# Kernel tuning notes

Hardware: AMD Instinct MI355X
Metric: run time of the kernel (lower is better)

## Reference

```python
"""Two-layer hybrid decoder trunk (YOCO-style dual path), adaLN-conditioned.

Layer 0 (mixer A): pre-RMSNorm + adaLN -> short gated convolution
    y = W_out( B * conv_w3( C * (W_in x) ) ), with a causal depthwise width-3 conv,
    followed by a squared-ReLU MLP sub-layer.
Shared K/V: computed once from the residual stream after the last A layer
    (RMSNorm + adaLN shift/scale -> one combined projection that yields the K/V of
    all three NSA branches; compressed keys/values come from an MLP over
    overlapping blocks; keys get per-head RMS norm).
Layer 1 (mixer B): pre-RMSNorm + adaLN -> native sparse attention with
    compressed-block, gathered top-k selected-block and sliding-window branches,
    combined by learned sigmoid gates, then a squared-ReLU MLP sub-layer.
Every sub-layer: x <- x + gate(c) * f(rmsnorm(x) * (1 + scale(c)) + shift(c)).
No positional encoding (NoPE); everything is causal.

Inputs: x (BATCH, SEQ, D_MODEL), c (BATCH, D_MODEL), plus parameters.
Output: (BATCH, SEQ, D_MODEL).
"""
import jax, jax.numpy as jnp
from jax import lax
import numpy as np

D_MODEL = 1024
BATCH = 8
SEQ = 2048
DEPTH = 2

N_A_LAYERS = DEPTH // 2
N_B_LAYERS = DEPTH - N_A_LAYERS
CONV_WIDTH = 3
D_FF = 4 * D_MODEL
HEAD_DIM = 64
N_HEADS = D_MODEL // HEAD_DIM
N_KV_GROUPS = 4
HEADS_PER_GROUP = N_HEADS // N_KV_GROUPS
N_BRANCH = 3
CMP_BLOCK = 32
CMP_STRIDE = 16
CMP_HIDDEN = 4 * HEAD_DIM
SEL_BLOCK = 64
N_SEL = 16
WINDOW = 512
Q_BLOCK = 64
EPS = 1e-6
NEG = -1e30
BIG = 1e30


def rms_norm(x, gain):
    xf = x.astype(jnp.float32)
    y = xf * lax.rsqrt(jnp.mean(xf * xf, axis=-1, keepdims=True) + EPS)
    return (y * gain.astype(jnp.float32)).astype(x.dtype)


def modulate(h, shift, scale):
    return h * (1 + scale[:, None, :]) + shift[:, None, :]


def masked_softmax(s, mask):
    s = jnp.where(mask, s.astype(jnp.float32), NEG)
    p = jnp.where(mask, jnp.exp(s - jnp.max(s, axis=-1, keepdims=True)), 0.0)
    return p / jnp.maximum(jnp.sum(p, axis=-1, keepdims=True), 1e-30)


def short_conv_mixer(h, w_in, conv_w, w_out):
    gate_b, gate_c, u = jnp.split(h @ w_in, 3, axis=-1)
    v = gate_c * u
    v = lax.conv_general_dilated(
        v, conv_w[:, None, :], window_strides=(1,),
        padding=[(CONV_WIDTH - 1, 0)],
        dimension_numbers=("NWC", "WIO", "NWC"),
        feature_group_count=v.shape[-1])
    return (gate_b * v) @ w_out


def squared_relu_mlp(h, w1, w2):
    return jnp.square(jax.nn.relu(h @ w1)) @ w2


def n_compressed(seq):
    return (seq - CMP_BLOCK) // CMP_STRIDE + 1


def cmp_to_sel_matrix(seq):
    n_cmp, n_sel = n_compressed(seq), seq // SEL_BLOCK
    c0 = np.arange(n_cmp)[:, None] * CMP_STRIDE
    s0 = np.arange(n_sel)[None, :] * SEL_BLOCK
    ov = np.minimum(c0 + CMP_BLOCK, s0 + SEL_BLOCK) - np.maximum(c0, s0)
    return (np.clip(ov, 0, None) / CMP_BLOCK).astype(np.float32)


def shared_kv(h, w_kv, k_gain, cmp_pe, cmp_w1, cmp_w2):
    B, S, _ = h.shape
    kv = (h @ w_kv).reshape(B, S, 2 * N_BRANCH, N_KV_GROUPS, HEAD_DIM)
    kv = kv.transpose(2, 0, 3, 1, 4)
    kc_raw, vc_raw, ks, vs, kw, vw = kv[0], kv[1], kv[2], kv[3], kv[4], kv[5]
    n_cmp = n_compressed(S)
    idx = np.arange(n_cmp)[:, None] * CMP_STRIDE + np.arange(CMP_BLOCK)[None, :]

    def compress(t, pe, w1, w2):
        blk = t[:, :, idx, :] + pe
        blk = blk.reshape(B, N_KV_GROUPS, n_cmp, CMP_BLOCK * HEAD_DIM)
        return jax.nn.gelu(blk @ w1) @ w2

    kc = rms_norm(compress(kc_raw, cmp_pe[0], cmp_w1[0], cmp_w2[0]), k_gain[0])
    vc = compress(vc_raw, cmp_pe[1], cmp_w1[1], cmp_w2[1])
    ks = rms_norm(ks, k_gain[1])
    kw = rms_norm(kw, k_gain[2])
    pad = ((0, 0), (0, 0), (WINDOW, 0), (0, 0))
    return kc, vc, ks, vs, jnp.pad(kw, pad), jnp.pad(vw, pad)


def nsa_attention(h, w_qg, q_gain, w_o, kc, vc, ks, vs, kw, vw):
    B, S, _ = h.shape
    G, Hg = N_KV_GROUPS, HEADS_PER_GROUP
    qg = h @ w_qg
    q = qg[..., :N_HEADS * HEAD_DIM].reshape(B, S, N_HEADS, HEAD_DIM)
    q = rms_norm(q, q_gain) * (HEAD_DIM ** -0.5)
    q = q.reshape(B, S, G, Hg, HEAD_DIM).transpose(0, 2, 3, 1, 4)
    gates = jax.nn.sigmoid(qg[..., N_HEADS * HEAD_DIM:].astype(jnp.float32))
    gates = gates.reshape(B, S, G, Hg, N_BRANCH).transpose(0, 2, 3, 1, 4)

    n_cmp = kc.shape[2]
    n_sel = S // SEL_BLOCK
    n_top = min(N_SEL, n_sel)
    cmp_map = jnp.asarray(cmp_to_sel_matrix(S))
    cmp_end = jnp.arange(n_cmp) * CMP_STRIDE + CMP_BLOCK - 1
    sel_ids = jnp.arange(n_sel)
    b_ix = jnp.arange(B)[:, None, None, None]
    g_ix = jnp.arange(G)[None, :, None, None]

    def query_block(s0):
        qb = lax.dynamic_slice_in_dim(q, s0, Q_BLOCK, axis=3)
        gb = lax.dynamic_slice_in_dim(gates, s0, Q_BLOCK, axis=3)
        t = s0 + jnp.arange(Q_BLOCK)
        sc = jnp.einsum("bgkqd,bgnd->bgkqn", qb, kc)
        p_cmp = masked_softmax(sc, cmp_end[None, :] <= t[:, None])
        o_cmp = jnp.einsum("bgkqn,bgnd->bgkqd", p_cmp.astype(vc.dtype), vc)
        imp = jnp.einsum("bgkqn,nj->bgqj", p_cmp, cmp_map)
        cur = t[:, None] // SEL_BLOCK
        forced = (sel_ids[None] == 0) | (sel_ids[None] == cur) | (sel_ids[None] == cur - 1)
        causal = sel_ids[None] * SEL_BLOCK <= t[:, None]
        score = jnp.where(forced, BIG, jnp.where(causal, imp, NEG))
        _, top = lax.top_k(score, n_top)
        tok = (top[..., None] * SEL_BLOCK + jnp.arange(SEL_BLOCK)).reshape(
            B, G, Q_BLOCK, n_top * SEL_BLOCK)
        k_sel = ks[b_ix, g_ix, tok]
        v_sel = vs[b_ix, g_ix, tok]
        ss = jnp.einsum("bgkqd,bgqmd->bgkqm", qb, k_sel)
        p_sel = masked_softmax(ss, (tok <= t[:, None])[:, :, None])
        o_sel = jnp.einsum("bgkqm,bgqmd->bgkqd", p_sel.astype(v_sel.dtype), v_sel)
        k_win = lax.dynamic_slice_in_dim(kw, s0, WINDOW + Q_BLOCK, axis=2)
        v_win = lax.dynamic_slice_in_dim(vw, s0, WINDOW + Q_BLOCK, axis=2)
        kpos = s0 - WINDOW + jnp.arange(WINDOW + Q_BLOCK)
        wmask = ((kpos[None] <= t[:, None]) & (kpos[None] > t[:, None] - WINDOW)
                 & (kpos[None] >= 0))
        sw = jnp.einsum("bgkqd,bgnd->bgkqn", qb, k_win)
        p_win = masked_softmax(sw, wmask)
        o_win = jnp.einsum("bgkqn,bgnd->bgkqd", p_win.astype(v_win.dtype), v_win)
        o = gb[..., 0:1] * o_cmp + gb[..., 1:2] * o_sel + gb[..., 2:3] * o_win
        return o.astype(qb.dtype)

    starts = jnp.arange(S // Q_BLOCK) * Q_BLOCK
    out = lax.map(query_block, starts)
    out = out.transpose(1, 0, 4, 2, 3, 5).reshape(B, S, N_HEADS * HEAD_DIM)
    return out @ w_o


def setup_inputs(seed: int = 0) -> dict:
    key = jax.random.key(seed)
    ks = jax.random.split(key, 24)
    D, G = D_MODEL, N_KV_GROUPS
    nrm = jax.random.normal
    f32 = jnp.float32
    return {
        "x": nrm(ks[0], (BATCH, SEQ, D), f32),
        "c": nrm(ks[1], (BATCH, D), f32),
        "norm_gain": 1.0 + 0.1 * nrm(ks[2], (DEPTH, 2, D), f32),
        "w_ada": 0.5 * D ** -0.5 * nrm(ks[3], (DEPTH, D, 6 * D), f32),
        "b_ada": 0.01 * nrm(ks[4], (DEPTH, 6 * D), f32),
        "w_a_in": D ** -0.5 * nrm(ks[5], (N_A_LAYERS, D, 3 * D), f32),
        "conv_w": CONV_WIDTH ** -0.5 * nrm(ks[6], (N_A_LAYERS, CONV_WIDTH, D), f32),
        "w_a_out": D ** -0.5 * nrm(ks[7], (N_A_LAYERS, D, D), f32),
        "w_qg": D ** -0.5 * nrm(ks[8], (N_B_LAYERS, D, N_HEADS * HEAD_DIM + N_BRANCH * N_HEADS), f32),
        "q_gain": 1.0 + 0.1 * nrm(ks[9], (N_B_LAYERS, HEAD_DIM), f32),
        "w_o": (N_HEADS * HEAD_DIM) ** -0.5 * nrm(ks[10], (N_B_LAYERS, N_HEADS * HEAD_DIM, D), f32),
        "kv_norm_gain": 1.0 + 0.1 * nrm(ks[11], (D,), f32),
        "w_ada_kv": 0.5 * D ** -0.5 * nrm(ks[12], (D, 2 * D), f32),
        "b_ada_kv": 0.01 * nrm(ks[13], (2 * D,), f32),
        "w_kv": D ** -0.5 * nrm(ks[14], (D, 2 * N_BRANCH * G * HEAD_DIM), f32),
        "k_gain": 1.0 + 0.1 * nrm(ks[15], (N_BRANCH, HEAD_DIM), f32),
        "cmp_pe": 0.2 * nrm(ks[16], (2, CMP_BLOCK, HEAD_DIM), f32),
        "cmp_w1": (CMP_BLOCK * HEAD_DIM) ** -0.5 * nrm(ks[17], (2, CMP_BLOCK * HEAD_DIM, CMP_HIDDEN), f32),
        "cmp_w2": CMP_HIDDEN ** -0.5 * nrm(ks[18], (2, CMP_HIDDEN, HEAD_DIM), f32),
        "w_mlp1": D ** -0.5 * nrm(ks[19], (DEPTH, D, D_FF), f32),
        "w_mlp2": D_FF ** -0.5 * nrm(ks[20], (DEPTH, D_FF, D), f32),
    }


def reference(x, c, norm_gain, w_ada, b_ada, w_a_in, conv_w, w_a_out, w_qg, q_gain, w_o,
              kv_norm_gain, w_ada_kv, b_ada_kv, w_kv, k_gain, cmp_pe, cmp_w1, cmp_w2,
              w_mlp1, w_mlp2):
    c_act = jax.nn.silu(c)
    kvs = None
    for i in range(DEPTH):
        mod = c_act @ w_ada[i] + b_ada[i]
        sh1, sc1, g1, sh2, sc2, g2 = jnp.split(mod, 6, axis=-1)
        if i == N_A_LAYERS:
            sh_kv, sc_kv = jnp.split(c_act @ w_ada_kv + b_ada_kv, 2, axis=-1)
            h_kv = modulate(rms_norm(x, kv_norm_gain), sh_kv, sc_kv)
            kvs = shared_kv(h_kv, w_kv, k_gain, cmp_pe, cmp_w1, cmp_w2)
        h = modulate(rms_norm(x, norm_gain[i, 0]), sh1, sc1)
        if i < N_A_LAYERS:
            mix = short_conv_mixer(h, w_a_in[i], conv_w[i], w_a_out[i])
        else:
            j = i - N_A_LAYERS
            mix = nsa_attention(h, w_qg[j], q_gain[j], w_o[j], *kvs)
        x = x + g1[:, None, :] * mix
        h = modulate(rms_norm(x, norm_gain[i, 1]), sh2, sc2)
        x = x + g2[:, None, :] * squared_relu_mlp(h, w_mlp1[i], w_mlp2[i])
    return x
```

## Files before the change

kernel.hip:

```cpp
#include <hip/hip_runtime.h>
#include <cstdio>
#include <cstdint>
#include <cmath>

#ifndef MK_N_LAUNCHES
#define MK_N_LAUNCHES 1
#endif
constexpr int N_PHASES = 13;

#define LAS __attribute__((address_space(3)))
typedef unsigned short bf16_t;
typedef short bf16x8 __attribute__((ext_vector_type(8)));
typedef short s16x4 __attribute__((ext_vector_type(4)));
typedef float f32x2 __attribute__((ext_vector_type(2)));
typedef float f32x4 __attribute__((ext_vector_type(4)));
typedef float f32x16 __attribute__((ext_vector_type(16)));
typedef unsigned u32x4 __attribute__((ext_vector_type(4)));
typedef unsigned u32x2 __attribute__((ext_vector_type(2)));
typedef __bf16 bf16x2_t __attribute__((ext_vector_type(2)));

constexpr int BATCH = 8, SEQ = 2048, DM = 1024, FF = 4096, M_TOK = BATCH * SEQ;
constexpr int NKVQ = 2816;
constexpr float EPS = 1e-6f;
constexpr float QSCALE = 0.125f * 1.4426950408889634f;

constexpr size_t MiB = 1u << 20;
constexpr size_t WS_ZERO = 0, ZERO_BYTES = 1 * MiB;
constexpr size_t WS_MOD0 = 0, WS_MOD1 = 196608, WS_MODKV = 393216;
constexpr size_t WS_SS1 = 524288, WS_SS2 = 589824, WS_SS3 = 655360;
constexpr size_t WS_BAR = 786432;
constexpr size_t WS_BM1L0 = 1 * MiB, WS_BM1L1 = WS_BM1L0 + 131072, WS_BKVQ = WS_BM1L1 + 131072, WS_PEB = WS_BKVQ + 131072, WS_WC2 = WS_PEB + 4096;
constexpr size_t WS_WAIN = 2 * MiB, WS_WAOUT = 8 * MiB, WS_WM1 = 10 * MiB  , WS_WM2 = 26 * MiB  , WS_WKVQ = 42 * MiB, WS_WO = 48 * MiB, WS_WC1 = 50 * MiB;
constexpr size_t WS_R = 56 * MiB;
constexpr size_t SLAB = 16 * MiB;
constexpr size_t SO_GB = 0, SO_V = 4 * MiB, SO_Y = 8 * MiB;
constexpr size_t WS_H = WS_R;
constexpr size_t SO_Q = 0, SO_KV = 4 * MiB  , SO_O = 10 * MiB, SO_GATES = 14 * MiB  , SO_KC = 14 * MiB + 512 * 1024  , SO_VC = SO_KC + 65536;
constexpr size_t WS_A1 = 184 * MiB, WS_A2 = 216 * MiB, WS_END = 248 * MiB;

constexpr int LDS_BYTES = 147456;
constexpr int NWAVES = 8;

__device__ __forceinline__ unsigned cvtpk(float lo, float hi) { f32x2 v = {lo, hi}; bf16x2_t b = __builtin_convertvector(v, bf16x2_t); return __builtin_bit_cast(unsigned, b); }
__device__ __forceinline__ float bf_lo(unsigned u) { return __builtin_bit_cast(float, u << 16); }
__device__ __forceinline__ float bf_hi(unsigned u) { return __builtin_bit_cast(float, u & 0xffff0000u); }
__device__ __forceinline__ float wave_sum(float v) {
#pragma unroll
    for (int o = 1; o < 64; o <<= 1) v += __shfl_xor(v, o);
    return v;
}
#define LDS_WAIT() asm volatile("s_waitcnt lgkmcnt(0)" ::: "memory")
#define LAUNDER(x) asm volatile("" : "+v"(x))

namespace pg8 {
constexpr int BM = 256, BK = 64, HALF = 128, HTB = HALF * BK * 2, STAGE_BYTES = 8 * HTB, NXCD = 8, WGM = 8, VEC_LDS = 131072;
__host__ __device__ __forceinline__ int lds_byte(int r, int c) { const int st = (r >> 4) * 2 + (c >> 5), rr = r & 15, cc = c & 31, ob = rr * 64 + cc * 2; return st * 1024 + (ob ^ (((ob >> 9) & 1) << 5)); }
__host__ __device__ __forceinline__ void stage_rc(int b, int& R, int& C) { const int st = b / 1024, sb = b % 1024, swz = sb ^ (((sb >> 9) & 1) << 5); R = (st >> 1) * 16 + swz / 64; C = (st & 1) * 32 + (swz % 64) / 2; }
__host__ __device__ __forceinline__ int perm32(int rho) { const int n = rho >> 4, i = rho & 15; return 8 * (i >> 2) + 4 * n + (i & 3); }

struct Unit { int pm, pn; };
struct Gemm { const bf16_t* A; const bf16_t* A2; int pn_split; const bf16_t* Bt; int M, N, K; size_t abatch; };

struct StaticOrder {
    int nM, nN, nwg, G, c, ain;
    __device__ __forceinline__ void init(int M, int N, int G_, int c_) { nM = M / BM; nN = N / BM; nwg = nM * nN; G = G_; c = c_; ain = 0; }
    __device__ __forceinline__ void init_ain(int G_, int c_) { init(M_TOK, 3072, G_, c_); ain = 1; }
    __device__ __forceinline__ bool next(int i, Unit& u) const {
        if (ain) { if (i >= 3) return false; const int x = c & 7, rk = c >> 3, p = rk >> 3; u.pm = 8 * x + (rk & 7); u.pn = (i == 2) ? p : 4 + 2 * p + i; return true; }
        const long L = (long)i * G + c; if (L >= nwg) return false;
        int wgid = (int)L; { const int q = nwg / NXCD, r = nwg % NXCD, xcd = wgid % NXCD, off = wgid / NXCD; wgid = (xcd < r ? xcd * (q + 1) : r * (q + 1) + (xcd - r) * q) + off; }
        const int nig = WGM * nN, gid = wgid / nig, fm = gid * WGM, gsz = (nM - fm) < WGM ? (nM - fm) : WGM;
        u.pm = fm + ((wgid % nig) % gsz); u.pn = (wgid % nig) / gsz; return true;
    }
};

template <class Epi>
__device__ __forceinline__ void gemm_phase(LAS unsigned char* lds, const Gemm g, const StaticOrder& S, const Epi& E) {
    const int tid = threadIdx.x, wid = __builtin_amdgcn_readfirstlane(tid >> 6), lane = tid & 63, wr = wid >> 2, wc = wid & 3, fr = lane & 15, fq = lane >> 4;
    const int K = g.K, nt = K / BK;
    unsigned voffA[2], voffB[2];
#pragma unroll
    for (int i = 0; i < 2; ++i) { int R, C; stage_rc(tid * 16 + i * 8192, R, C); const int Rb = Epi::PERM ? ((R & ~31) + perm32(R & 31)) : R;
        voffA[i] = (unsigned)(R * K + C) * 2u; voffB[i] = (unsigned)(Rb * K + C) * 2u; }
    const size_t kstep = (size_t)(BK * 2);
    const size_t hstep = (size_t)HALF * K * 2;
    const size_t tstep = 2 * hstep;
    const unsigned ldsw = (unsigned)wid * 1024u;
    const int aoff = lds_byte(wr * 64 + fr, fq * 8), boff = lds_byte(wc * 32 + fr, fq * 8);
#define PG8_SA(b, h) (((b) * 2 + (h)) * HTB)
#define PG8_SB(b, h) ((4 + (b) * 2 + (h)) * HTB)
#define PG8_STAGE(bufoff, gbase, voff) do { _Pragma("unroll") for (int _i = 0; _i < 2; ++_i) \
        __builtin_amdgcn_global_load_lds((const unsigned*)((const char*)(gbase) + (voff)[_i]), (LAS unsigned*)(lds + (bufoff) + ldsw + _i * 8192), 16, 0, 0); } while (0)
#define PG8_LDA(dst, b, h) do { _Pragma("unroll") for (int m = 0; m < 4; ++m) _Pragma("unroll") for (int k = 0; k < 2; ++k) dst[m][k] = *(const LAS bf16x8*)(lds + PG8_SA(b, h) + aoff + m * 2048 + k * 1024); } while (0)
#define PG8_LDB(dst, b, h) do { _Pragma("unroll") for (int n = 0; n < 2; ++n) _Pragma("unroll") for (int k = 0; k < 2; ++k) dst[n][k] = *(const LAS bf16x8*)(lds + PG8_SB(b, h) + boff + n * 2048 + k * 1024); } while (0)
#define PG8_MMA(ai, bj, At, Bt) do { __builtin_amdgcn_s_setprio(1); _Pragma("unroll") for (int m = 0; m < 4; ++m) _Pragma("unroll") for (int n = 0; n < 2; ++n) _Pragma("unroll") for (int k = 0; k < 2; ++k) \
        acc[ai][bj][m][n] = __builtin_amdgcn_mfma_f32_16x16x32_bf16(Bt[n][k], At[m][k], acc[ai][bj][m][n], 0, 0, 0); __builtin_amdgcn_s_setprio(0); } while (0)
#define PG8_WAIT_V(n) asm volatile("s_waitcnt vmcnt(" #n ")" ::: "memory")
#define PG8_WAIT_L(n) asm volatile("s_waitcnt lgkmcnt(" #n ")" ::: "memory")
#define PG8_BAR __builtin_amdgcn_s_barrier()
#define PG8_SCHED __builtin_amdgcn_sched_barrier(0)
#define PG8_ABASE(u) ((const char*)((u).pn < g.pn_split ? g.A : g.A2) + (size_t)((u).pm >> 3) * g.abatch + (size_t)((u).pm & 7) * tstep)
    Unit cur, nxt; int ui = 0;
    if (!S.next(0, cur)) return;
    f32x4 acc[2][2][4][2];
#pragma unroll
    for (int a = 0; a < 2; ++a)
#pragma unroll
        for (int b = 0; b < 2; ++b)
#pragma unroll
            for (int m = 0; m < 4; ++m)
#pragma unroll
                for (int n = 0; n < 2; ++n) acc[a][b][m][n] = (f32x4){0.f, 0.f, 0.f, 0.f};
    bf16x8 At[4][2], B0[2][2], B1[2][2];
    const char* cA = PG8_ABASE(cur); const char* cB = (const char*)g.Bt + (size_t)cur.pn * tstep;
#define PG8_VEC(u, slot) do { if (Epi::HAS_VEC && wid == 0) { \
        __builtin_amdgcn_global_load_lds((const unsigned*)(E.vec_rows(u) + 4 * lane), (LAS unsigned*)(lds + VEC_LDS + (slot) * 2048), 16, 0, 0); \
        __builtin_amdgcn_global_load_lds((const unsigned*)(E.vec_cols(u) + 4 * lane), (LAS unsigned*)(lds + VEC_LDS + (slot) * 2048 + 1024), 16, 0, 0); } } while (0)
    PG8_VEC(cur, 0);
    PG8_STAGE(PG8_SB(0, 0), cB, voffB); PG8_STAGE(PG8_SB(0, 1), cB + hstep, voffB); PG8_STAGE(PG8_SA(0, 0), cA, voffA); PG8_STAGE(PG8_SA(0, 1), cA + hstep, voffA);
    if (wr == 1) PG8_BAR;
    PG8_WAIT_V(2); PG8_BAR;
    PG8_STAGE(PG8_SB(1, 0), cB + kstep, voffB); PG8_STAGE(PG8_SA(1, 0), cA + kstep, voffA); PG8_STAGE(PG8_SB(1, 1), cB + hstep + kstep, voffB);
    PG8_WAIT_V(6); PG8_BAR;
    for (;;) {
        const bool has_next = S.next(ui + 1, nxt);
        const char* nA = has_next ? PG8_ABASE(nxt) : cA; const char* nB = has_next ? (const char*)g.Bt + (size_t)nxt.pn * tstep : cB;
        for (int t = 0; t < nt; t += 2) {
            const bool last = (t == nt - 2);
            const char* a1 = cA + (size_t)(t + 1) * kstep;
            const char* a2 = last ? nA : cA + (size_t)(t + 2) * kstep; const char* b2 = last ? nB : cB + (size_t)(t + 2) * kstep;
            const char* a3 = a2 + kstep; const char* b3 = b2 + kstep;
            PG8_LDB(B0, 0, 0); PG8_LDB(B1, 0, 1); PG8_SCHED; PG8_LDA(At, 0, 0); PG8_STAGE(PG8_SA(1, 1), a1 + hstep, voffA);
            PG8_WAIT_V(8); PG8_WAIT_L(0); PG8_BAR; PG8_MMA(0, 0, At, B0); PG8_MMA(0, 1, At, B1); PG8_BAR; PG8_SCHED;
            PG8_LDA(At, 0, 1); PG8_STAGE(PG8_SB(0, 0), b2, voffB); PG8_STAGE(PG8_SB(0, 1), b2 + hstep, voffB); PG8_STAGE(PG8_SA(0, 0), a2, voffA);
            PG8_WAIT_V(8); PG8_WAIT_L(0); PG8_BAR; PG8_MMA(1, 0, At, B0); PG8_MMA(1, 1, At, B1); PG8_BAR; PG8_SCHED;
            PG8_LDB(B0, 1, 0); PG8_LDB(B1, 1, 1); PG8_SCHED; PG8_LDA(At, 1, 0); PG8_STAGE(PG8_SA(0, 1), a2 + hstep, voffA);
            PG8_WAIT_V(8); PG8_WAIT_L(0); PG8_BAR; PG8_MMA(0, 0, At, B0); PG8_MMA(0, 1, At, B1); PG8_BAR; PG8_SCHED;
            PG8_LDA(At, 1, 1); PG8_STAGE(PG8_SB(1, 0), b3, voffB); PG8_STAGE(PG8_SB(1, 1), b3 + hstep, voffB); PG8_STAGE(PG8_SA(1, 0), a3, voffA);
            PG8_WAIT_V(8); PG8_WAIT_L(0); PG8_BAR; PG8_MMA(1, 0, At, B0); PG8_MMA(1, 1, At, B1); PG8_BAR; PG8_SCHED;
        }
        if (wr == 0) PG8_BAR;
        E(acc, cur, wr, wc, fr, fq, ui & 1);
        if (!has_next) break;
        PG8_VEC(nxt, (ui + 1) & 1);
#pragma unroll
        for (int a = 0; a < 2; ++a)
#pragma unroll
            for (int b = 0; b < 2; ++b)
#pragma unroll
                for (int m = 0; m < 4; ++m)
#pragma unroll
                    for (int n = 0; n < 2; ++n) acc[a][b][m][n] = (f32x4){0.f, 0.f, 0.f, 0.f};
        cur = nxt; cA = nA; cB = nB; ++ui;
        if (wr == 1) PG8_BAR;
    }
    PG8_WAIT_V(0);
    PG8_BAR;
#undef PG8_SA
#undef PG8_SB
#undef PG8_STAGE
#undef PG8_LDA
#undef PG8_LDB
#undef PG8_MMA
#undef PG8_WAIT_V
#undef PG8_WAIT_L
#undef PG8_BAR
#undef PG8_SCHED
#undef PG8_ABASE
#undef PG8_VEC
}

typedef f32x4 Acc[2][2][4][2];

struct EpiAin {
    static constexpr bool PERM = true, HAS_VEC = false;
    __device__ __forceinline__ const float* vec_rows(const Unit&) const { return nullptr; } __device__ __forceinline__ const float* vec_cols(const Unit&) const { return nullptr; }
    static constexpr bool HAS_PRE = false; struct Pre {};
    unsigned char* slab0;
    const float* conv_w;
    LAS unsigned char* lds;
    __device__ __forceinline__ void operator()(const Acc& acc, const Unit& u, int wr, int wc, int fr, int fq, int vslot) const {
        const int rip0 = wr * 64 + fr;
        const int row0 = (u.pm & 7) * BM + rip0;
        unsigned char* slab = slab0 + (size_t)(u.pm >> 3) * SLAB;
        bf16_t* V = (bf16_t*)(slab + SO_V);
        if (u.pn < 4) {
            bf16_t* Y = (bf16_t*)(slab + SO_Y); bf16_t* GBH = (bf16_t*)(slab + SO_GB) + (size_t)(u.pm & 7) * 2 * DM;
            const int col0 = u.pn * BM + wc * 32 + 8 * fq;
            {
                const int lane_ = threadIdx.x & 63, wid_ = __builtin_amdgcn_readfirstlane(threadIdx.x >> 6);
                asm volatile("s_waitcnt vmcnt(0)\n\ts_barrier" ::: "memory");
                const bf16_t* gsrc = V + ((size_t)((u.pm & 7) * BM) + 32 * wid_) * DM + u.pn * BM;
                const int rl_ = lane_ >> 5, cp_ = lane_ & 31;
                unsigned vo_[4];
#pragma unroll
                for (int k = 0; k < 4; ++k) vo_[k] = (unsigned)(rl_ * DM + ((cp_ ^ (((2 * k + rl_) & 7) << 2)) << 3));
#pragma unroll
                for (int i = 0; i < 16; ++i)
                    __builtin_amdgcn_global_load_lds((const unsigned*)((gsrc + (size_t)(2 * i) * DM) + vo_[i & 3]), (LAS unsigned*)(lds + (32 * wid_ + 2 * i) * 512), 16, 0, 0);
                asm volatile("s_waitcnt vmcnt(0)\n\ts_barrier" ::: "memory");
            }
            const LAS unsigned char* ldr = lds + rip0 * 512;
            int sw_[3];
#pragma unroll
            for (int k = 0; k < 3; ++k) sw_[k] = ((fr - k) & 7) << 2;
#pragma unroll
            for (int bj = 0; bj < 2; ++bj) { const int cw = col0 + bj * HALF; const int ch = 16 * bj + 4 * wc + fq;
                f32x4 w0[2], w1[2], w2[2];
#pragma unroll
                for (int n = 0; n < 2; ++n) { w0[n] = *(const f32x4*)(conv_w + cw + 4 * n); w1[n] = *(const f32x4*)(conv_w + DM + cw + 4 * n); w2[n] = *(const f32x4*)(conv_w + 2 * DM + cw + 4 * n); }
#pragma unroll
                for (int ai = 0; ai < 2; ++ai)
#pragma unroll
                    for (int m = 0; m < 4; ++m) { const int rip = rip0 + ai * HALF + m * 16;
                        const f32x4 g0 = acc[ai][bj][m][0], g1 = acc[ai][bj][m][1];
                        u32x4 w;
                        if (rip >= 2) {
                            const LAS unsigned char* rp = ldr + (ai * HALF + m * 16) * 512;
                            const u32x4 a = *(const LAS u32x4*)(rp + ((ch ^ sw_[0]) << 4)), b1 = *(const LAS u32x4*)(rp - 512 + ((ch ^ sw_[1]) << 4)), b2 = *(const LAS u32x4*)(rp - 1024 + ((ch ^ sw_[2]) << 4));
                            const f32x4 v0a = (f32x4){bf_lo(a.x), bf_hi(a.x), bf_lo(a.y), bf_hi(a.y)}, v0b = (f32x4){bf_lo(a.z), bf_hi(a.z), bf_lo(a.w), bf_hi(a.w)};
                            const f32x4 v1a = (f32x4){bf_lo(b1.x), bf_hi(b1.x), bf_lo(b1.y), bf_hi(b1.y)}, v1b = (f32x4){bf_lo(b1.z), bf_hi(b1.z), bf_lo(b1.w), bf_hi(b1.w)};
                            const f32x4 v2a = (f32x4){bf_lo(b2.x), bf_hi(b2.x), bf_lo(b2.y), bf_hi(b2.y)}, v2b = (f32x4){bf_lo(b2.z), bf_hi(b2.z), bf_lo(b2.w), bf_hi(b2.w)};
                            const f32x4 ya = g0 * (w2[0] * v0a + w1[0] * v1a + w0[0] * v2a), yb = g1 * (w2[1] * v0b + w1[1] * v1b + w0[1] * v2b);
                            w.x = cvtpk(ya[0], ya[1]); w.y = cvtpk(ya[2], ya[3]); w.z = cvtpk(yb[0], yb[1]); w.w = cvtpk(yb[2], yb[3]);
                            *(u32x4*)(Y + (size_t)(row0 + ai * HALF + m * 16) * DM + cw) = w;
                        } else {
                            w.x = cvtpk(g0[0], g0[1]); w.y = cvtpk(g0[2], g0[3]); w.z = cvtpk(g1[0], g1[1]); w.w = cvtpk(g1[2], g1[3]);
                            *(u32x4*)(GBH + (size_t)rip * DM + cw) = w;
                        } }
            }
        } else {
            const int col0 = (u.pn - 4) * HALF + wc * 32 + 8 * fq;
#pragma unroll
            for (int ai = 0; ai < 2; ++ai)
#pragma unroll
                for (int m = 0; m < 4; ++m) { bf16_t* rowp = V + (size_t)(row0 + ai * HALF + m * 16) * DM + col0;
                    const f32x4 v0 = acc[ai][0][m][0] * acc[ai][1][m][0], v1 = acc[ai][0][m][1] * acc[ai][1][m][1];
                    u32x4 w; w.x = cvtpk(v0[0], v0[1]); w.y = cvtpk(v0[2], v0[3]); w.z = cvtpk(v1[0], v1[1]); w.w = cvtpk(v1[2], v1[3]);
                    *(u32x4*)rowp = w; }
        }
    }
};

constexpr int RES_AUX = 2;
template <int NA, int INM, int OUTM> struct EpiRes {
    static constexpr bool PERM = true, HAS_VEC = false;
    __device__ __forceinline__ const float* vec_rows(const Unit&) const { return nullptr; } __device__ __forceinline__ const float* vec_cols(const Unit&) const { return nullptr; }
    const void* xin; void* xout; const float* gate; int gate_stride;
    const float* gain0; const float* sc0; int sc0_stride; bf16_t* A0;
    const float* gain1; const float* sc1; int sc1_stride; bf16_t* A1;
    float* sumsq;
    const float* gain_in; const float* sc_in; int sc_in_stride;
    LAS unsigned char* lds = nullptr;
    __device__ __forceinline__ void operator()(const Acc& acc, const Unit& u, int wr, int wc, int fr, int fq, int vslot) const {
        constexpr bool IN16 = INM != 0;
        const int b = u.pm >> 3;
        const int row0 = u.pm * BM + wr * 64 + fr, col0 = u.pn * BM + wc * 32 + 8 * fq;
        const size_t tbase = (size_t)u.pm * BM * DM + (size_t)u.pn * BM;
        const unsigned loff = (unsigned)((wr * 64 + fr) * DM + wc * 32 + 8 * fq);
        f32x4 gv[2][2], a0[2][2], a1[2][2], ia[2][2];
        constexpr int NH = IN16 ? 1 : 2, ROWB = IN16 ? 512 : 1024;
        const int lane_ = threadIdx.x & 63, wid_ = __builtin_amdgcn_readfirstlane(threadIdx.x >> 6);
        asm volatile("s_waitcnt vmcnt(0)\n\ts_barrier" ::: "memory");
#pragma unroll
        for (int hh = 0; hh < NH; ++hh) {
            if (hh > 0) asm volatile("s_waitcnt lgkmcnt(0)\n\ts_barrier" ::: "memory");
            if constexpr (IN16) {
                const bf16_t* gsrc = (const bf16_t*)xin + tbase + (size_t)(32 * wid_) * DM;
                const int rl_ = lane_ >> 5, cp_ = lane_ & 31;
                unsigned vo_[4];
#pragma unroll
                for (int k = 0; k < 4; ++k) vo_[k] = (unsigned)(rl_ * DM + ((cp_ ^ (((2 * k + rl_) & 7) << 2)) << 3));
#pragma unroll
                for (int i = 0; i < 16; ++i)
                    __builtin_amdgcn_global_load_lds((const unsigned*)((gsrc + (size_t)(2 * i) * DM) + vo_[i & 3]), (LAS unsigned*)(lds + (32 * wid_ + 2 * i) * 512), 16, 0, RES_AUX);
            } else {
                const float* gsrc = (const float*)xin + tbase + (size_t)(hh * HALF + 16 * wid_) * DM;
#pragma unroll 2
                for (int i = 0; i < 16; ++i)
                    __builtin_amdgcn_global_load_lds((const unsigned*)((gsrc + (size_t)i * DM) + (unsigned)((lane_ ^ i) << 2)), (LAS unsigned*)(lds + (16 * wid_ + i) * 1024), 16, 0, RES_AUX);
            }
            if (hh == 0) {
#pragma unroll
                for (int bj = 0; bj < 2; ++bj)
#pragma unroll
                    for (int n = 0; n < 2; ++n) { const int c = col0 + bj * HALF + 4 * n;
                        gv[bj][n] = *(const f32x4*)(gate + (size_t)b * gate_stride + c);
                        if (NA >= 1) a0[bj][n] = *(const f32x4*)(gain0 + c) * (*(const f32x4*)(sc0 + (size_t)b * sc0_stride + c) + 1.0f);
                        if (NA >= 2) a1[bj][n] = *(const f32x4*)(gain1 + c) * (*(const f32x4*)(sc1 + (size_t)b * sc1_stride + c) + 1.0f);
                        if (INM == 2) { const f32x4 t = *(const f32x4*)(gain_in + c) * (*(const f32x4*)(sc_in + (size_t)b * sc_in_stride + c) + 1.0f); ia[bj][n] = (f32x4){1.0f / t[0], 1.0f / t[1], 1.0f / t[2], 1.0f / t[3]}; } }
            }
            asm volatile("s_waitcnt vmcnt(0)\n\ts_barrier" ::: "memory");
            const LAS unsigned char* ldr = lds + (wr * 64 + fr) * ROWB;
#pragma unroll
            for (int qq = 0; qq < 8 / NH; ++qq) { const int q = hh * (8 / NH) + qq, ai = q >> 2, m = q & 3; const int row = row0 + ai * HALF + m * 16; const size_t off = tbase + (size_t)((ai * HALF + m * 16) * DM); float ss = 0.f;
#pragma unroll
                for (int bj = 0; bj < 2; ++bj) { const size_t o = off + bj * HALF;
                    f32x4 x0, x1;
                    if constexpr (IN16) { const u32x4 w = *(const LAS u32x4*)(ldr + (ai * HALF + m * 16) * 512 + (((16 * bj + 4 * wc + fq) ^ ((fr & 7) << 2)) << 4));
                        x0 = (f32x4){bf_lo(w.x), bf_hi(w.x), bf_lo(w.y), bf_hi(w.y)}; x1 = (f32x4){bf_lo(w.z), bf_hi(w.z), bf_lo(w.w), bf_hi(w.w)}; }
                    else { const int c0_ = 32 * bj + 8 * wc + 2 * fq; x0 = *(const LAS f32x4*)(ldr + (m * 16) * 1024 + ((c0_ ^ fr) << 4)); x1 = *(const LAS f32x4*)(ldr + (m * 16) * 1024 + (((c0_ + 1) ^ fr) << 4)); }
                    if (INM == 2) { x0 = x0 * ia[bj][0]; x1 = x1 * ia[bj][1]; }
                    x0 = x0 + gv[bj][0] * acc[ai][bj][m][0]; x1 = x1 + gv[bj][1] * acc[ai][bj][m][1];
                    if (OUTM == 0) {
                        f32x4 s0 = x0, s1 = x1;
#pragma unroll
                        for (int e = 0; e < 4; ++e) { auto rr = __builtin_amdgcn_permlane16_swap(__float_as_uint(s0[e]), __float_as_uint(s1[e]), false, false);
                            rr = __builtin_amdgcn_permlane32_swap(rr[0], rr[1], false, false); s0[e] = __uint_as_float(rr[0]); s1[e] = __uint_as_float(rr[1]); }
                        const int adj0 = -4 * fq, adj1 = 16 - 4 * fq;
                        *(f32x4*)(((float*)xout + o) + (loff + adj0)) = s0; *(f32x4*)(((float*)xout + o) + (loff + adj1)) = s1; }
                    if (NA >= 1) { ss += ((x0[0] * x0[0] + x0[1] * x0[1]) + (x0[2] * x0[2] + x0[3] * x0[3])) + ((x1[0] * x1[0] + x1[1] * x1[1]) + (x1[2] * x1[2] + x1[3] * x1[3]));
                        const f32x4 t0 = x0 * a0[bj][0], t1 = x1 * a0[bj][1]; u32x4 w; w.x = cvtpk(t0[0], t0[1]); w.y = cvtpk(t0[2], t0[3]); w.z = cvtpk(t1[0], t1[1]); w.w = cvtpk(t1[2], t1[3]); *(u32x4*)((A0 + o) + loff) = w; }
                    if (NA >= 2) { const f32x4 t0 = x0 * a1[bj][0], t1 = x1 * a1[bj][1]; u32x4 w; w.x = cvtpk(t0[0], t0[1]); w.y = cvtpk(t0[2], t0[3]); w.z = cvtpk(t1[0], t1[1]); w.w = cvtpk(t1[2], t1[3]); *(u32x4*)((A1 + o) + loff) = w; } }
                if (NA >= 1) { ss += __shfl_xor(ss, 16); ss += __shfl_xor(ss, 32); if (fq == 0) unsafeAtomicAdd(sumsq + row, ss); } }
        }
    }
};

struct EpiMlp1 {
    static constexpr bool PERM = true, HAS_VEC = true;
    bf16_t* H; const float* bias; const float* sumsq; LAS unsigned char* lds;
    __device__ __forceinline__ const float* vec_rows(const Unit& u) const { return sumsq + (size_t)u.pm * BM; }
    __device__ __forceinline__ const float* vec_cols(const Unit& u) const { return bias + (size_t)(u.pm >> 3) * FF + (size_t)u.pn * BM; }
    __device__ __forceinline__ void operator()(const Acc& acc, const Unit& u, int wr, int wc, int fr, int fq, int vslot) const {
        const int row0 = u.pm * BM + wr * 64 + fr, col0 = u.pn * BM + wc * 32 + 8 * fq;
        const LAS float* lv = (const LAS float*)(lds + VEC_LDS + vslot * 2048);
        f32x4 bv[2][2];
#pragma unroll
        for (int bj = 0; bj < 2; ++bj)
#pragma unroll
            for (int n = 0; n < 2; ++n) bv[bj][n] = *(const LAS f32x4*)(lv + 256 + bj * HALF + wc * 32 + 8 * fq + 4 * n);
        float ssv[8];
#pragma unroll
        for (int q = 0; q < 8; ++q) ssv[q] = lv[wr * 64 + fr + (q >> 2) * HALF + (q & 3) * 16];
        asm volatile("" : "+v"(ssv[0]), "+v"(ssv[1]), "+v"(ssv[2]), "+v"(ssv[3]), "+v"(ssv[4]), "+v"(ssv[5]), "+v"(ssv[6]), "+v"(ssv[7]));
#pragma unroll
        for (int ai = 0; ai < 2; ++ai)
#pragma unroll
            for (int m = 0; m < 4; ++m) { const int row = row0 + ai * HALF + m * 16; const float rs = rsqrtf(ssv[ai * 4 + m] * (1.0f / DM) + EPS);
                bf16_t* rowp = H + (size_t)row * FF + col0;
#pragma unroll
                for (int bj = 0; bj < 2; ++bj) { f32x4 v0 = acc[ai][bj][m][0] * rs + bv[bj][0], v1 = acc[ai][bj][m][1] * rs + bv[bj][1];
#pragma unroll
                    for (int e = 0; e < 4; ++e) { const float r0 = fmaxf(v0[e], 0.f), r1 = fmaxf(v1[e], 0.f); v0[e] = r0 * r0; v1[e] = r1 * r1; }
                    u32x4 w; w.x = cvtpk(v0[0], v0[1]); w.y = cvtpk(v0[2], v0[3]); w.z = cvtpk(v1[0], v1[1]); w.w = cvtpk(v1[2], v1[3]);
                    *(u32x4*)(rowp + bj * HALF) = w; } }
    }
};

struct EpiKVQ {
    static constexpr bool PERM = true, HAS_VEC = true;
    unsigned char* slab0; const float* bias; const float* sumsq; const float* k_gain; const float* q_gain; LAS unsigned char* lds;
    __device__ __forceinline__ const float* vec_rows(const Unit& u) const { return sumsq + (size_t)u.pm * BM; }
    __device__ __forceinline__ const float* vec_cols(const Unit& u) const { return bias + (size_t)(u.pm >> 3) * NKVQ + (size_t)u.pn * BM; }
    __device__ __forceinline__ void operator()(const Acc& acc, const Unit& u, int wr, int wc, int fr, int fq, int vslot) const {
        const int b = u.pm >> 3, pn = u.pn;
        const int row0 = u.pm * BM + wr * 64 + fr;
        unsigned char* slab = slab0 + (size_t)b * SLAB;
        bf16_t* KV = (bf16_t*)(slab + SO_KV); bf16_t* Q = (bf16_t*)(slab + SO_Q); float* gates = (float*)(slab + SO_GATES);
        const LAS float* lv = (const LAS float*)(lds + VEC_LDS + vslot * 2048);
        f32x4 bv[2][2];
#pragma unroll
        for (int bj = 0; bj < 2; ++bj)
#pragma unroll
            for (int n = 0; n < 2; ++n) bv[bj][n] = *(const LAS f32x4*)(lv + 256 + bj * HALF + wc * 32 + 8 * fq + 4 * n);
        float ssv[8];
#pragma unroll
        for (int q = 0; q < 8; ++q) ssv[q] = lv[wr * 64 + fr + (q >> 2) * HALF + (q & 3) * 16];
        asm volatile("" : "+v"(ssv[0]), "+v"(ssv[1]), "+v"(ssv[2]), "+v"(ssv[3]), "+v"(ssv[4]), "+v"(ssv[5]), "+v"(ssv[6]), "+v"(ssv[7]));
        if (pn == 10) {
            if (wc < 2) {
#pragma unroll
                for (int ai = 0; ai < 2; ++ai)
#pragma unroll
                    for (int m = 0; m < 4; ++m) { const int row = row0 + ai * HALF + m * 16; const float rs = rsqrtf(ssv[ai * 4 + m] * (1.0f / DM) + EPS);
#pragma unroll
                        for (int n = 0; n < 2; ++n) { const int c = wc * 32 + 8 * fq + 4 * n;
                            if (c < 48) { const f32x4 v = acc[ai][0][m][n] * rs + bv[0][n]; f32x4 o;
#pragma unroll
                                for (int e = 0; e < 4; ++e) o[e] = 1.0f / (1.0f + __expf(-v[e]));
                                *(f32x4*)(gates + (size_t)(row & (SEQ - 1)) * 48 + c) = o; } } }
            }
            return;
        }
        const bool is_q = pn >= 6;
        const bool do_norm = is_q || pn == 2 || pn == 4;
        f32x4 gn[2][2];
        { const float* gp = is_q ? q_gain : (k_gain + (pn == 2 ? 64 : 128)); const float sc = is_q ? QSCALE : 1.0f;
#pragma unroll
          for (int bj = 0; bj < 2; ++bj)
#pragma unroll
              for (int n = 0; n < 2; ++n) gn[bj][n] = do_norm ? *(const f32x4*)(gp + 32 * bj + 8 * fq + 4 * n) * sc : (f32x4){1.f, 1.f, 1.f, 1.f}; }
#pragma unroll
        for (int ai = 0; ai < 2; ++ai)
#pragma unroll
            for (int m = 0; m < 4; ++m) { const int row = row0 + ai * HALF + m * 16; const float rs = rsqrtf(ssv[ai * 4 + m] * (1.0f / DM) + EPS);
                f32x4 v[2][2]; float ss = 0.f;
#pragma unroll
                for (int bj = 0; bj < 2; ++bj)
#pragma unroll
                    for (int n = 0; n < 2; ++n) { v[bj][n] = acc[ai][bj][m][n] * rs + bv[bj][n]; const f32x4 t = v[bj][n]; ss += (t[0] * t[0] + t[1] * t[1]) + (t[2] * t[2] + t[3] * t[3]); }
                float hs = 1.0f;
                if (do_norm) { ss += __shfl_xor(ss, 16); ss += __shfl_xor(ss, 32); hs = rsqrtf(ss * (1.0f / 64.0f) + EPS); }
                bf16_t* rowp;
                if (is_q) rowp = Q + (size_t)(row & (SEQ - 1)) * DM + ((pn - 6) * 4 + wc) * 64 + 8 * fq;
                else rowp = KV + ((size_t)(pn * 4 + wc) * SEQ + (row & (SEQ - 1))) * 64 + 8 * fq;
#pragma unroll
                for (int bj = 0; bj < 2; ++bj) { const f32x4 v0 = v[bj][0] * hs * gn[bj][0], v1 = v[bj][1] * hs * gn[bj][1];
                    u32x4 w; w.x = cvtpk(v0[0], v0[1]); w.y = cvtpk(v0[2], v0[3]); w.z = cvtpk(v1[0], v1[1]); w.w = cvtpk(v1[2], v1[3]);
                    *(u32x4*)(rowp + 32 * bj) = w; } }
    }
};
}

namespace att {
constexpr int SLOTB = 8192;
constexpr int L_K = 0, L_V = 3 * SLOTB, L_WS = 6 * SLOTB, L_SEL = L_WS + 4096, L_NIB = L_SEL + 256, L_SC = L_NIB + 768, L_IA = L_SC + 8704, L_IB = L_IA + 33792, L_END = L_IB + 33792, L_OST = L_IA;
static_assert(L_END <= 131072 && (L_IA % 16) == 0 && (L_SC % 16) == 0, "attention LDS map");
#define SBAR() __builtin_amdgcn_sched_barrier(0)
#define ATT_WAIT_BAR(N) asm volatile("s_waitcnt vmcnt(" #N ") lgkmcnt(0)\n\ts_barrier" ::: "memory")
__device__ __forceinline__ int crow(int r, int hi) { return (r & 3) + 8 * (r >> 2) + 4 * hi; }
__device__ __forceinline__ void glds16(const void* gsrc, unsigned lds_dst) { unsigned keep;
    asm volatile("s_mov_b32 %0, m0\n\ts_mov_b32 m0, %2\n\ts_nop 0\n\tglobal_load_lds_dwordx4 %1, off\n\ts_mov_b32 m0, %0" : "=&s"(keep) : "v"(gsrc), "s"(lds_dst) : "memory"); }

__device__ __forceinline__ void qkt_c(f32x16& p0, f32x16& p1, const LAS unsigned char* Kslot, const bf16x8* qr, const f32x16& ci, int r32, int hi) {
    const LAS unsigned char* kb = Kslot + hi * 1024 + r32 * 16;
    bf16x8 kf[8];
#pragma unroll
    for (int i = 0; i < 8; ++i) kf[i] = *(const LAS bf16x8*)(kb + (i >> 1) * 2048 + (i & 1) * 512);
    asm volatile("" : "+v"(kf[0]), "+v"(kf[1]), "+v"(kf[2]), "+v"(kf[3]), "+v"(kf[4]), "+v"(kf[5]), "+v"(kf[6]), "+v"(kf[7]));
    p0 = __builtin_amdgcn_mfma_f32_32x32x16_bf16(kf[0], qr[0], ci, 0, 0, 0); p1 = __builtin_amdgcn_mfma_f32_32x32x16_bf16(kf[1], qr[0], ci, 0, 0, 0);
#pragma unroll
    for (int d0 = 1; d0 < 4; ++d0) { p0 = __builtin_amdgcn_mfma_f32_32x32x16_bf16(kf[2 * d0], qr[d0], p0, 0, 0, 0); p1 = __builtin_amdgcn_mfma_f32_32x32x16_bf16(kf[2 * d0 + 1], qr[d0], p1, 0, 0, 0); }
}
__device__ __forceinline__ void qkt(f32x16& p0, f32x16& p1, const LAS unsigned char* Kslot, const bf16x8* qr, int r32, int hi) {
    const LAS unsigned char* kb = Kslot + hi * 1024 + r32 * 16;
    bf16x8 kf[8];
#pragma unroll
    for (int i = 0; i < 8; ++i) kf[i] = *(const LAS bf16x8*)(kb + (i >> 1) * 2048 + (i & 1) * 512);
    asm volatile("" : "+v"(kf[0]), "+v"(kf[1]), "+v"(kf[2]), "+v"(kf[3]), "+v"(kf[4]), "+v"(kf[5]), "+v"(kf[6]), "+v"(kf[7]));
    const f32x16 z = f32x16{};
    p0 = __builtin_amdgcn_mfma_f32_32x32x16_bf16(kf[0], qr[0], z, 0, 0, 0); p1 = __builtin_amdgcn_mfma_f32_32x32x16_bf16(kf[1], qr[0], z, 0, 0, 0);
#pragma unroll
    for (int d0 = 1; d0 < 4; ++d0) { p0 = __builtin_amdgcn_mfma_f32_32x32x16_bf16(kf[2 * d0], qr[d0], p0, 0, 0, 0); p1 = __builtin_amdgcn_mfma_f32_32x32x16_bf16(kf[2 * d0 + 1], qr[d0], p1, 0, 0, 0); }
}
__device__ __forceinline__ void range_mask(f32x16& p0, f32x16& p1, int lo, int hv, int hi) {
    const int lo2 = lo - 4 * hi, hv2 = hv - 4 * hi;
#pragma unroll
    for (int r = 0; r < 16; ++r) { const int kc = (r & 3) + 8 * (r >> 2); if (kc < lo2 || kc > hv2) p0[r] = -INFINITY; if (kc + 32 < lo2 || kc + 32 > hv2) p1[r] = -INFINITY; }
}
__device__ __forceinline__ float max3f(float a, float b, float c) { float r; asm("v_max3_f32 %0, %1, %2, %3" : "=v"(r) : "v"(a), "v"(b), "v"(c)); return r; }
__device__ __forceinline__ float max2f(float a, float b) { float r; asm("v_max_f32_e32 %0, %1, %2" : "=v"(r) : "v"(a), "v"(b)); return r; }
__device__ __forceinline__ float rowmax(const f32x16& p0, const f32x16& p1) {
    float a = max3f(p0[0], p0[1], p1[0]), b = max3f(p0[2], p0[3], p1[1]); a = max3f(a, p1[2], p1[3]);
#pragma unroll
    for (int r = 4; r < 16; r += 4) { a = max3f(a, p0[r], p0[r + 1]); b = max3f(b, p0[r + 2], p0[r + 3]); a = max3f(a, p1[r], p1[r + 1]); b = max3f(b, p1[r + 2], p1[r + 3]); }
    const float m = max2f(a, b);
    auto rr = __builtin_amdgcn_permlane32_swap(__float_as_uint(m), __float_as_uint(m), false, false);
    return max2f(__uint_as_float(rr[0]), __uint_as_float(rr[1]));
}
__device__ __forceinline__ float halfsum(float a) {
    auto rr = __builtin_amdgcn_permlane32_swap(__float_as_uint(a), __float_as_uint(a), false, false);
    return __uint_as_float(rr[0]) + __uint_as_float(rr[1]);
}
__device__ __forceinline__ void pv(f32x16* o, int vb, bf16x8 pa0, bf16x8 pa1, bf16x8 pa2, bf16x8 pa3) {
    s16x4 lo[8], hi4[8];
#pragma unroll
    for (int q = 0; q < 8; ++q) {
        asm volatile("ds_read_b64_tr_b16 %0,%1 offset:%c2" : "=&v"(lo[q]) : "v"(vb), "i"((q >> 2) * 4096 + (q & 3) * 1024) : "memory");
        asm volatile("ds_read_b64_tr_b16 %0,%1 offset:%c2" : "=&v"(hi4[q]) : "v"(vb), "i"((q >> 2) * 4096 + (q & 3) * 1024 + 512) : "memory"); }
    asm volatile("s_waitcnt lgkmcnt(0)" ::: "memory"); SBAR();
#define PK(k) (bf16x8){lo[k][0], lo[k][1], lo[k][2], lo[k][3], hi4[k][0], hi4[k][1], hi4[k][2], hi4[k][3]}
    o[0] = __builtin_amdgcn_mfma_f32_32x32x16_bf16(pa0, PK(0), o[0], 0, 0, 0);
    o[1] = __builtin_amdgcn_mfma_f32_32x32x16_bf16(pa0, PK(4), o[1], 0, 0, 0);
    o[0] = __builtin_amdgcn_mfma_f32_32x32x16_bf16(pa1, PK(1), o[0], 0, 0, 0);
    o[1] = __builtin_amdgcn_mfma_f32_32x32x16_bf16(pa1, PK(5), o[1], 0, 0, 0);
    o[0] = __builtin_amdgcn_mfma_f32_32x32x16_bf16(pa2, PK(2), o[0], 0, 0, 0);
    o[1] = __builtin_amdgcn_mfma_f32_32x32x16_bf16(pa2, PK(6), o[1], 0, 0, 0);
    o[0] = __builtin_amdgcn_mfma_f32_32x32x16_bf16(pa3, PK(3), o[0], 0, 0, 0);
    o[1] = __builtin_amdgcn_mfma_f32_32x32x16_bf16(pa3, PK(7), o[1], 0, 0, 0);
#undef PK
}
__device__ __forceinline__ bf16x8 pack8(const f32x16& p, int base) {
    u32x4 w; w.x = cvtpk(p[base], p[base + 1]); w.y = cvtpk(p[base + 2], p[base + 3]); w.z = cvtpk(p[base + 4], p[base + 5]); w.w = cvtpk(p[base + 6], p[base + 7]);
    return __builtin_bit_cast(bf16x8, w);
}
__device__ __forceinline__ void row_bcast(float v, float (&out)[16], LAS float* wsf, int r32, int hi) {
    if (hi == 0) wsf[r32] = v;
#pragma unroll
    for (int i = 0; i < 4; ++i) { const f32x4 t = *(const LAS f32x4*)(wsf + 8 * i + 4 * hi); out[4 * i] = t[0]; out[4 * i + 1] = t[1]; out[4 * i + 2] = t[2]; out[4 * i + 3] = t[3]; }
}

struct Ctx {
    int lane, r32, hi, wid, ql, qb; unsigned lds0; LAS unsigned char* shm; LAS float* wsf; int koff, voff; unsigned kdst, vdst; int vb0;
};
__device__ __forceinline__ void dma_k(const Ctx& c, const bf16_t* base, int tile, int slot) { glds16(base + (size_t)tile * 4096 + c.koff, (unsigned)__builtin_amdgcn_readfirstlane(c.kdst + slot * SLOTB)); }
__device__ __forceinline__ void dma_v(const Ctx& c, const bf16_t* base, int tile, int slot) { glds16(base + (size_t)tile * 4096 + c.voff, (unsigned)__builtin_amdgcn_readfirstlane(c.vdst + slot * SLOTB)); }

constexpr float THR = 8.0f;
struct BrState { float mhat, l; f32x16 negm; f32x16 o[2]; };
__device__ __forceinline__ void br_reset(BrState& st) { st.mhat = 0.f; st.l = 0.f; st.negm = f32x16{}; st.o[0] = f32x16{}; st.o[1] = f32x16{}; }
__device__ __forceinline__ void stream_step(const Ctx& c, int slot, const bf16x8* qr, bool row_on, bool use_range, int lo, int hv, bool first, BrState& st) {
    f32x16 p0, p1;
    if (__any(!row_on)) { f32x16 ci;
#pragma unroll
        for (int r = 0; r < 16; ++r) ci[r] = row_on ? st.negm[r] : -INFINITY;
        qkt_c(p0, p1, c.shm + L_K + slot * SLOTB, qr, ci, c.r32, c.hi);
    } else qkt_c(p0, p1, c.shm + L_K + slot * SLOTB, qr, st.negm, c.r32, c.hi);
    if (use_range) range_mask(p0, p1, lo, hv, c.hi);
    const float rm = rowmax(p0, p1);
    if (first || __any(rm > THR)) {
        float dl = first ? rm : fmaxf(rm, 0.f);
        if (dl == -INFINITY) dl = 0.f;
        st.mhat += dl;
#pragma unroll
        for (int r = 0; r < 16; ++r) { p0[r] -= dl; p1[r] -= dl; st.negm[r] = -st.mhat; }
        if (!first) { const float f = __builtin_amdgcn_exp2f(-dl); st.l *= f; float al[16]; row_bcast(f, al, c.wsf, c.r32, c.hi);
#pragma unroll
            for (int r = 0; r < 16; ++r) { st.o[0][r] *= al[r]; st.o[1][r] *= al[r]; } }
    }
#pragma unroll
    for (int r = 0; r < 16; ++r) { p0[r] = __builtin_amdgcn_exp2f(p0[r]); p1[r] = __builtin_amdgcn_exp2f(p1[r]); }
    { const f32x16 sv = p0 + p1; st.l += ((sv[0] + sv[1]) + (sv[2] + sv[3])) + ((sv[4] + sv[5]) + (sv[6] + sv[7])) + ((sv[8] + sv[9]) + (sv[10] + sv[11])) + ((sv[12] + sv[13]) + (sv[14] + sv[15])); }
    pv(st.o, c.vb0 + slot * SLOTB, pack8(p0, 0), pack8(p0, 8), pack8(p1, 0), pack8(p1, 8));
}
struct Cursor { unsigned sm, wm; };
__device__ __forceinline__ int cur_pop(Cursor& k, int& br) {
    if (k.sm) { const int t = __builtin_ctz(k.sm); k.sm &= k.sm - 1u; br = 1; return t; }
    const int t = 31 - __builtin_clz(k.wm); k.wm &= ~(1u << t); br = 2; return t;
}

typedef __attribute__((address_space(3))) const char* lds_cptr;
typedef short v4i16_t __attribute__((ext_vector_type(4)));
__device__ __forceinline__ void kload8(bf16x8* kf, lds_cptr kp) {
    kf[0] = *(const LAS bf16x8*)(kp);        kf[1] = *(const LAS bf16x8*)(kp + 512);
    kf[2] = *(const LAS bf16x8*)(kp + 2048); kf[3] = *(const LAS bf16x8*)(kp + 2560);
    kf[4] = *(const LAS bf16x8*)(kp + 4096); kf[5] = *(const LAS bf16x8*)(kp + 4608);
    kf[6] = *(const LAS bf16x8*)(kp + 6144); kf[7] = *(const LAS bf16x8*)(kp + 6656);
}
__device__ __forceinline__ void kload2(bf16x8* kf, lds_cptr kp, int j) { kf[2 * j] = *(const LAS bf16x8*)(kp + j * 2048); kf[2 * j + 1] = *(const LAS bf16x8*)(kp + j * 2048 + 512); }
__device__ __forceinline__ s16x4 vtr(lds_cptr p) { return __builtin_bit_cast(s16x4, __builtin_amdgcn_ds_read_tr16_b64_v4i16((LAS v4i16_t*)p)); }
__device__ __forceinline__ float fadd_s(float a, float b) { float r; asm("v_add_f32_e32 %0, %1, %2" : "=v"(r) : "v"(a), "v"(b)); return r; }
__device__ __forceinline__ float fsub_s(float a, float b) { float r; asm("v_sub_f32_e32 %0, %1, %2" : "=v"(r) : "v"(a), "v"(b)); return r; }
template <int THRL>
__device__ __forceinline__ void sel_stream(const Ctx& c, const bf16_t* Kb, const bf16_t* Vb, const bf16x8* qr, unsigned msel, int qb, f32x16* o, float& l_out) {
  const int lane = c.lane, r32 = c.r32, hi = c.hi;
  LAS float* wsf = c.wsf;
  const lds_cptr shm3 = (lds_cptr)c.shm;
  const lds_cptr kp0 = shm3 + L_K + hi * 1024 + r32 * 16;
  const lds_cptr vp0 = shm3 + L_V + ((lane >> 4) & 1) * 32 + (lane & 3) * 8 + (4 * hi + ((lane & 15) >> 2)) * 64;
  const int NTr = qb + 1, NT = NTr < 4 ? 4 : ((NTr + 1) & ~1);
  #define WAIT_BAR(N) asm volatile("s_waitcnt vmcnt(" #N ") lgkmcnt(0)\n\ts_barrier":::"memory")
  #define TILE_OF(t) (((t) < NTr) ? (t) : qb)
  #define DMA_K(t, slotb) glds16(Kb + (size_t)TILE_OF(t) * 4096 + c.koff, (unsigned)__builtin_amdgcn_readfirstlane(c.kdst + (slotb)))
  #define DMA_V(t, slotb) glds16(Vb + (size_t)TILE_OF(t) * 4096 + c.voff, (unsigned)__builtin_amdgcn_readfirstlane(c.vdst + (slotb)))
  #define CMASK(P0, P1, t) do { const bool on_ = ((t) < NTr) && (((msel >> ((t) & 31)) & 1u) != 0u); \
      if (__any(!on_)) { const float ng_ = on_ ? 0.f : -INFINITY; _Pragma("unroll") for (int r = 0; r < 16; ++r) { P0[r] += ng_; P1[r] += ng_; } } \
      if ((t) == qb) range_mask(P0, P1, 0, c.ql, hi); } while (0)
  float mhat = 0.f, l_reg = 0.f; o[0] = f32x16{}; o[1] = f32x16{}; f32x16 negm = f32x16{}; asm volatile("" : "+v"(negm));
  bf16x8 kf[8];
  bool resc = false;
  #define START(P0,P1) do{ const float rm=rowmax(P0,P1); resc=false; \
    { const float dl=rm; mhat=fadd_s(mhat,dl); \
      _Pragma("unroll") for(int r=0;r<16;++r){P0[r]=fsub_s(P0[r],dl);P1[r]=fsub_s(P1[r],dl);} \
      _Pragma("unroll") for(int r=0;r<16;++r)negm[r]=-mhat; asm volatile("":"+v"(negm)); } \
    _Pragma("unroll") for(int r=0;r<16;++r)P0[r]=__builtin_amdgcn_exp2f(P0[r]); }while(0)
  #define RESC() do{ if(resc){ asm volatile("s_waitcnt lgkmcnt(0)":::"memory"); \
      _Pragma("unroll") for(int d_=0;d_<2;++d_) _Pragma("unroll") for(int r=0;r<16;++r)o[d_][r]*=wsf[crow(r,hi)]; } }while(0)
  f32x16 pA0,pA1,pB0,pB1;
  int sl_prev=SLOTB,sl_cur=2*SLOTB,sl_next=0;
  #define ROT() do{sl_prev=sl_cur;sl_cur=sl_next;sl_next=(sl_next==2*SLOTB)?0:sl_next+SLOTB;}while(0)
  DMA_K(1,0); DMA_K(2,SLOTB);
  { const f32x16 z = f32x16{}; qkt_c(pA0,pA1,c.shm+L_K+2*SLOTB,qr,z,r32,hi); }
  asm volatile("s_nop 15\n\ts_nop 7":"+v"(pA0),"+v"(pA1)); CMASK(pA0,pA1,0);
  START(pA0,pA1);
  _Pragma("unroll") for(int r=0;r<16;++r)pA1[r]=__builtin_amdgcn_exp2f(pA1[r]);
  WAIT_BAR(0);
  DMA_K(3,2*SLOTB);DMA_V(1,0);
  ROT();
  kload8(kf,kp0+sl_cur);
  WAIT_BAR(2);
  s16x4 vlo[8],vhi[8]; u32x4 pw0,pw1,pw2,pw3;
  #define PKW(P,B) cvtpk(P[B],P[B+1])
  #define PAF(k) __builtin_bit_cast(bf16x8,pw##k)
  #define VFR(i) (bf16x8){vlo[i][0],vlo[i][1],vlo[i][2],vlo[i][3],vhi[i][0],vhi[i][1],vhi[i][2],vhi[i][3]}
  #define PIN(x) asm volatile("":"+v"(x))
  #define MX3(a,b,c) __builtin_fmaxf(__builtin_fmaxf((a),(b)),(c))
  #define GAPA(MF,A0,A1,A2,A3,W0,W1,PW) do{ MF; sacc+=A0; sacc+=A1; sacc+=A2; sacc+=A3; PIN(sacc); W0; W1; PIN(PW); SBAR(); }while(0)
  #define EX(v) __builtin_amdgcn_exp2f(v)
  #define GAPB(MF,X,B) do{ MF; X[B]=EX(X[B]); X[B+1]=EX(X[B+1]); X[B+2]=EX(X[B+2]); X[B+3]=EX(X[B+3]); PIN(X); SBAR(); }while(0)
  #define VRD(i) do{ vlo[i]=vtr(vp_+(((i)>>2)*4096+((i)&3)*1024)); vhi[i]=vtr(vp_+(((i)>>2)*4096+((i)&3)*1024+512)); }while(0)
  #define KRD(G,j) do{ if(G){ kload2(kf,kp0+sl_next,j); SBAR(); } }while(0)
  #define STEP(C0,C1,P0,P1,t,GK,GV,GL) do{ SBAR(); \
    const lds_cptr vp_=vp0+sl_prev; \
    VRD(0); SBAR(); float sacc=(P0[0]+P0[1]); \
    GAPA(C0=__builtin_amdgcn_mfma_f32_32x32x16_bf16(kf[0],qr[0],negm,0,0,0), P0[2],P0[3],P0[4],P0[5],     pw0[0]=PKW(P0,0), pw0[1]=PKW(P0,2), pw0); \
    VRD(4); SBAR(); GAPA(C1=__builtin_amdgcn_mfma_f32_32x32x16_bf16(kf[1],qr[0],negm,0,0,0), P0[6],P0[7],P0[8],P0[9],     pw0[2]=PKW(P0,4), pw0[3]=PKW(P0,6), pw0); \
    VRD(1); SBAR(); GAPA(C0=__builtin_amdgcn_mfma_f32_32x32x16_bf16(kf[2],qr[1],C0,0,0,0),   P0[10],P0[11],P0[12],P0[13], pw1[0]=PKW(P0,8), pw1[1]=PKW(P0,10), pw1); \
    VRD(5); SBAR(); GAPA(C1=__builtin_amdgcn_mfma_f32_32x32x16_bf16(kf[3],qr[1],C1,0,0,0),   P0[14],P0[15],P1[0],P1[1],   pw1[2]=PKW(P0,12),pw1[3]=PKW(P0,14), pw1); \
    VRD(2); SBAR(); GAPA(C0=__builtin_amdgcn_mfma_f32_32x32x16_bf16(kf[4],qr[2],C0,0,0,0),   P1[2],P1[3],P1[4],P1[5],     pw2[0]=PKW(P1,0), pw2[1]=PKW(P1,2), pw2); \
    VRD(6); SBAR(); GAPA(C1=__builtin_amdgcn_mfma_f32_32x32x16_bf16(kf[5],qr[2],C1,0,0,0),   P1[6],P1[7],P1[8],P1[9],     pw2[2]=PKW(P1,4), pw2[3]=PKW(P1,6), pw2); \
    VRD(3); SBAR(); GAPA(C0=__builtin_amdgcn_mfma_f32_32x32x16_bf16(kf[6],qr[3],C0,0,0,0),   P1[10],P1[11],P1[12],P1[13], pw3[0]=PKW(P1,8), pw3[1]=PKW(P1,10), pw3); \
    VRD(7); SBAR(); GAPA(C1=__builtin_amdgcn_mfma_f32_32x32x16_bf16(kf[7],qr[3],C1,0,0,0),   P1[14],P1[15],0.f,0.f,       pw3[2]=PKW(P1,12),pw3[3]=PKW(P1,14), pw3); \
    l_reg+=sacc; \
    if(GK){DMA_K((t)+3,sl_cur);} if(GV){DMA_V((t)+1,sl_next);} \
    CMASK(C0,C1,t); \
    { float a=MX3(C0[0],C0[1],C1[0]),b=MX3(C0[2],C0[3],C1[1]); a=MX3(a,C1[2],C1[3]); \
      _Pragma("unroll") for(int r=4;r<16;r+=4){a=MX3(a,C0[r],C0[r+1]);b=MX3(b,C0[r+2],C0[r+3]);a=MX3(a,C1[r],C1[r+1]);b=MX3(b,C1[r+2],C1[r+3]);} \
      float rm=__builtin_fmaxf(a,b); { auto rr=__builtin_amdgcn_permlane32_swap(__float_as_uint(rm),__float_as_uint(rm),false,false); rm=__builtin_fmaxf(__uint_as_float(rr[0]),__uint_as_float(rr[1])); } \
      resc=false; \
      if(__builtin_expect(__any(rm>(float)THRL),0)){ const float dl=__builtin_fmaxf(rm,0.f); mhat+=dl; \
        _Pragma("unroll") for(int r=0;r<16;++r){C0[r]-=dl;C1[r]-=dl;} \
        _Pragma("unroll") for(int r=0;r<16;++r)negm[r]=-mhat; asm volatile("":"+v"(negm)); \
        const float f=__builtin_amdgcn_exp2f(-dl); l_reg*=f; if(hi==0)wsf[r32]=f; resc=true; } } \
    SBAR(); \
    GAPB(o[0]=__builtin_amdgcn_mfma_f32_32x32x16_bf16(PAF(0),VFR(0),o[0],0,0,0), C0,0); \
    GAPB(o[1]=__builtin_amdgcn_mfma_f32_32x32x16_bf16(PAF(0),VFR(4),o[1],0,0,0), C0,4); \
    KRD(GL,0); GAPB(o[0]=__builtin_amdgcn_mfma_f32_32x32x16_bf16(PAF(1),VFR(1),o[0],0,0,0), C0,8); \
    KRD(GL,1); GAPB(o[1]=__builtin_amdgcn_mfma_f32_32x32x16_bf16(PAF(1),VFR(5),o[1],0,0,0), C0,12); \
    KRD(GL,2); GAPB(o[0]=__builtin_amdgcn_mfma_f32_32x32x16_bf16(PAF(2),VFR(2),o[0],0,0,0), C1,0); \
    KRD(GL,3); GAPB(o[1]=__builtin_amdgcn_mfma_f32_32x32x16_bf16(PAF(2),VFR(6),o[1],0,0,0), C1,4); \
    GAPB(o[0]=__builtin_amdgcn_mfma_f32_32x32x16_bf16(PAF(3),VFR(3),o[0],0,0,0), C1,8); \
    GAPB(o[1]=__builtin_amdgcn_mfma_f32_32x32x16_bf16(PAF(3),VFR(7),o[1],0,0,0), C1,12); \
    }while(0)
  #define ENDW(tt) do{ if((tt)+3<NT){WAIT_BAR(2);} else if((tt)+2<NT){WAIT_BAR(1);} else {WAIT_BAR(0);} }while(0)
  int t=1;
  for(;t+1<NT;t+=2){
    STEP(pB0,pB1,pA0,pA1,t,(t+3<NT),(t+1<NT),(t+1<NT));       ENDW(t);   RESC(); ROT();
    STEP(pA0,pA1,pB0,pB1,t+1,(t+4<NT),(t+2<NT),(t+2<NT));     ENDW(t+1); RESC(); ROT();
  }
  STEP(pB0,pB1,pA0,pA1,NT-1,false,false,false); RESC();
  { float sacc=pB0[0]+pB0[1]; _Pragma("unroll") for(int r=2;r<16;++r)sacc+=pB0[r]; _Pragma("unroll") for(int r=0;r<16;++r)sacc+=pB1[r]; l_reg+=sacc;
    SBAR(); pv(o, c.vb0 + sl_cur, pack8(pB0,0), pack8(pB0,8), pack8(pB1,0), pack8(pB1,8)); }
  l_out = l_reg;
  asm volatile("s_waitcnt lgkmcnt(0)\n\ts_barrier":::"memory");
  #undef WAIT_BAR
  #undef TILE_OF
  #undef DMA_K
  #undef DMA_V
  #undef CMASK
  #undef START
  #undef RESC
  #undef ROT
  #undef PKW
  #undef PAF
  #undef VFR
  #undef PIN
  #undef MX3
  #undef GAPA
  #undef EX
  #undef GAPB
  #undef VRD
  #undef KRD
  #undef STEP
  #undef ENDW
}

__device__ __forceinline__ void attn_unit(int b, int g, int qb, unsigned char* slab, LAS unsigned char* shm) {
    const bf16_t* Q = (const bf16_t*)(slab + SO_Q); const bf16_t* KV = (const bf16_t*)(slab + SO_KV); const bf16_t* KC = (const bf16_t*)(slab + SO_KC); const bf16_t* VC = (const bf16_t*)(slab + SO_VC);
    const float* gates = (const float*)(slab + SO_GATES); bf16_t* O = (bf16_t*)(slab + SO_O);
    Ctx c;
    const int tid = threadIdx.x;
    c.lane = tid & 63; c.r32 = c.lane & 31; c.hi = c.lane >> 5; c.wid = __builtin_amdgcn_readfirstlane(tid >> 6);
    const int kh = c.wid >> 1, qh = c.wid & 1, head = g * 4 + kh;
    c.ql = qh * 32 + c.r32; c.qb = qb; c.shm = shm; c.lds0 = (unsigned)(size_t)shm;
    c.wsf = (LAS float*)(shm + L_WS) + c.wid * 128;
    c.koff = c.lane * 64 + c.wid * 8;
    c.voff = (16 * (c.wid & 3) + (c.lane >> 2)) * 64 + (c.wid >> 2) * 32 + (c.lane & 3) * 8;
    c.kdst = c.lds0 + L_K + c.wid * 1024; c.vdst = c.lds0 + L_V + c.wid * 1024;
    c.vb0 = (int)(c.lds0 + L_V) + ((c.lane >> 4) & 1) * 32 + (c.lane & 3) * 8 + (4 * c.hi + ((c.lane & 15) >> 2)) * 64;
    const int t = qb * 64 + c.ql;
    const size_t mrow = (size_t)t;
    const size_t bg = (size_t)g;
    const bf16_t* KSb = KV + ((size_t)2 * 4 + g) * (SEQ * 64);
    const bf16_t* VSb = KV + ((size_t)3 * 4 + g) * (SEQ * 64);
    const bf16_t* KWb = KV + ((size_t)4 * 4 + g) * (SEQ * 64);
    const bf16_t* VWb = KV + ((size_t)5 * 4 + g) * (SEQ * 64);
    const bf16_t* KCb = KC + bg * 8192; const bf16_t* VCb = VC + bg * 8192;
    dma_k(c, KCb, 0, 0); dma_k(c, KCb, 1, 1); dma_v(c, VCb, 0, 0); dma_v(c, VCb, 1, 1);
    dma_k(c, KSb, 0, 2); dma_v(c, VSb, 0, 2);
    bf16x8 qr[4];
    { const bf16_t* Qw = Q + mrow * DM + head * 64 + c.hi * 8;
#pragma unroll
      for (int d0 = 0; d0 < 4; ++d0) qr[d0] = *(const bf16x8*)(Qw + d0 * 16); }
    const float* gp = gates + mrow * 48 + head * 3;
    const float g0 = gp[0], g1 = gp[1], g2 = gp[2];
    f32x16 ot[2];
    f32x16 o[2];
    const bool two = qb >= 16;
    ATT_WAIT_BAR(2);
    {
        f32x16 a0, a1, b0, b1;
        qkt(a0, a1, shm + L_K, qr, c.r32, c.hi);
        const int nmax = (t >= 31) ? ((t - 31) >> 4) : -1;
        range_mask(a0, a1, 0, nmax, c.hi);
        float rm = rowmax(a0, a1);
        if (two) { qkt(b0, b1, shm + L_K + SLOTB, qr, c.r32, c.hi); range_mask(b0, b1, 0, nmax - 64, c.hi); rm = fmaxf(rm, rowmax(b0, b1)); }
        const float mu = (rm == -INFINITY) ? 0.f : rm;
        float s = 0.f;
#pragma unroll
        for (int r = 0; r < 16; ++r) { a0[r] = __builtin_amdgcn_exp2f(a0[r] - mu); a1[r] = __builtin_amdgcn_exp2f(a1[r] - mu); s += a0[r] + a1[r]; }
        if (two) {
#pragma unroll
            for (int r = 0; r < 16; ++r) { b0[r] = __builtin_amdgcn_exp2f(b0[r] - mu); b1[r] = __builtin_amdgcn_exp2f(b1[r] - mu); s += b0[r] + b1[r]; }
        }
        s = halfsum(s);
        const float inv = (s > 0.f) ? 1.0f / s : 0.f;
#pragma unroll
        for (int r = 0; r < 16; ++r) { a0[r] *= inv; a1[r] *= inv; }
        if (two) {
#pragma unroll
            for (int r = 0; r < 16; ++r) { b0[r] *= inv; b1[r] *= inv; }
            int qlx = c.ql; LAUNDER(qlx);
            LAS float* IA = (LAS float*)(shm + L_IA) + (kh * 64 + qlx) * 33;
            LAS float* IB = (LAS float*)(shm + L_IB) + (kh * 64 + qlx) * 33;
#pragma unroll
            for (int i = 0; i < 4; ++i) {
                const int j = 2 * i + c.hi;
                IA[j]      = a0[4 * i] + a0[4 * i + 1] + a0[4 * i + 2] + 0.5f * a0[4 * i + 3]; IB[j + 1]  = 0.5f * a0[4 * i + 3];
                IA[j + 8]  = a1[4 * i] + a1[4 * i + 1] + a1[4 * i + 2] + 0.5f * a1[4 * i + 3]; IB[j + 9]  = 0.5f * a1[4 * i + 3];
                IA[j + 16] = b0[4 * i] + b0[4 * i + 1] + b0[4 * i + 2] + 0.5f * b0[4 * i + 3]; IB[j + 17] = 0.5f * b0[4 * i + 3];
                IA[j + 24] = b1[4 * i] + b1[4 * i + 1] + b1[4 * i + 2] + 0.5f * b1[4 * i + 3]; IB[j + 25] = 0.5f * b1[4 * i + 3];
            }
        }
        o[0] = f32x16{}; o[1] = f32x16{};
        pv(o, c.vb0, pack8(a0, 0), pack8(a0, 8), pack8(a1, 0), pack8(a1, 8));
        if (two) pv(o, c.vb0 + SLOTB, pack8(b0, 0), pack8(b0, 8), pack8(b1, 0), pack8(b1, 8));
        float cf[16]; row_bcast(g0, cf, c.wsf, c.r32, c.hi);
#pragma unroll
        for (int r = 0; r < 16; ++r) { ot[0][r] = o[0][r] * cf[r]; ot[1][r] = o[1][r] * cf[r]; }
    }
    ATT_WAIT_BAR(0);
    LAS unsigned* SEL = (LAS unsigned*)(shm + L_SEL);
    if (two) {
        int q = tid & 63, jg = tid >> 6; LAUNDER(q); LAUNDER(jg);
        LAS float* SC = (LAS float*)(shm + L_SC);
        const LAS float* IA = (const LAS float*)(shm + L_IA); const LAS float* IB = (const LAS float*)(shm + L_IB);
#pragma unroll
        for (int jj = 0; jj < 4; ++jj) { const int j = 4 * jg + jj; float sc = 0.f;
#pragma unroll
            for (int k = 0; k < 4; ++k) { sc += IA[(k * 64 + q) * 33 + j]; if (j > 0) sc += IB[(k * 64 + q) * 33 + j]; }
            const bool forced = (j == 0) || (j == qb) || (j == qb - 1);
            SC[q * 33 + j] = forced ? 1e30f : ((j <= qb) ? sc : -1e30f); }
        ATT_WAIT_BAR(0);
        unsigned nib = 0u;
        float sj[4];
#pragma unroll
        for (int jj = 0; jj < 4; ++jj) sj[jj] = SC[q * 33 + 4 * jg + jj];
        int rank[4] = {0, 0, 0, 0};
        for (int i = 0; i < 32; ++i) { const float si = SC[q * 33 + i];
#pragma unroll
            for (int jj = 0; jj < 4; ++jj) { const int j = 4 * jg + jj; rank[jj] += (si > sj[jj] || (si == sj[jj] && i < j)) ? 1 : 0; } }
#pragma unroll
        for (int jj = 0; jj < 4; ++jj) nib |= (rank[jj] < 16 ? 1u : 0u) << jj;
        ((LAS unsigned char*)(shm + L_NIB))[q * 8 + jg] = (unsigned char)nib;
        ATT_WAIT_BAR(0);
        if (tid < 64) { unsigned mk = 0u; int tq = tid; LAUNDER(tq);
#pragma unroll
            for (int k = 0; k < 8; ++k) mk |= (unsigned)((LAS unsigned char*)(shm + L_NIB))[tq * 8 + k] << (4 * k);
            SEL[tq] = mk; }
        ATT_WAIT_BAR(0);
    } else {
        if (tid < 64) SEL[tid] = (1u << (qb + 1)) - 1u;
        ATT_WAIT_BAR(0);
    }
    int lnx = c.lane, qlx2 = c.ql; LAUNDER(lnx); LAUNDER(qlx2);
    LAS float* accp = (LAS float*)(shm + L_IA) + c.wid * 2048 + lnx;
#pragma unroll
    for (int r = 0; r < 16; ++r) { accp[r * 64] = ot[0][r]; accp[(16 + r) * 64] = ot[1][r]; }
    unsigned um = SEL[lnx];
#pragma unroll
    for (int sft = 1; sft < 64; sft <<= 1) um |= (unsigned)__shfl_xor((int)um, sft);
    um = (unsigned)__builtin_amdgcn_readfirstlane((int)um);
    um &= (qb == 31) ? 0xffffffffu : ((1u << (qb + 1)) - 1u);
    const unsigned msel = SEL[qlx2];
    (void)um;
    {
        float l_sel; f32x16 osel[2];
        sel_stream<8>(c, KSb, VSb, qr, msel, qb, osel, l_sel);
        const float lt = halfsum(l_sel);
        float cf[16]; row_bcast((lt > 0.f) ? g1 / lt : 0.f, cf, c.wsf, c.r32, c.hi);
#pragma unroll
        for (int r = 0; r < 16; ++r) { accp[r * 64] += osel[0][r] * cf[r]; accp[(16 + r) * 64] += osel[1][r] * cf[r]; }
    }
    {
        const int lo_t = qb >= 8 ? qb - 8 : 0, nw = qb - lo_t + 1;
        dma_k(c, KWb, qb, 0); dma_v(c, VWb, qb, 0);
        if (nw > 1) { dma_k(c, KWb, qb - 1, 1); dma_v(c, VWb, qb - 1, 1); }
        BrState st; br_reset(st);
        int slot = 0;
        for (int j = 0; j < nw; ++j) {
            if (j + 1 < nw) ATT_WAIT_BAR(2); else ATT_WAIT_BAR(0);
            if (j + 2 < nw) { const int ps = (slot == 0) ? 2 : slot - 1; dma_k(c, KWb, qb - j - 2, ps); dma_v(c, VWb, qb - j - 2, ps); }
            const int tc = qb - j;
            bool use_range = false; int lo = 0, hv = 63;
            if (j == 0) { use_range = true; hv = c.ql; }
            else if (tc == qb - 8) { use_range = true; lo = c.ql + 1; }
            stream_step(c, slot, qr, true, use_range, lo, hv, j == 0, st);
            slot = (slot == 2) ? 0 : slot + 1;
        }
        const float lt = halfsum(st.l);
        float cf[16]; row_bcast((lt > 0.f) ? g2 / lt : 0.f, cf, c.wsf, c.r32, c.hi);
#pragma unroll
        for (int r = 0; r < 16; ++r) { ot[0][r] = accp[r * 64] + st.o[0][r] * cf[r]; ot[1][r] = accp[(16 + r) * 64] + st.o[1][r] * cf[r]; }
        LDS_WAIT();
    }
    {
        LAS bf16_t* stg = (LAS bf16_t*)(shm + L_IA) + c.wid * 4096;
        int lny = c.lane; LAUNDER(lny);
        LAS bf16_t* stw = stg + ((lny >> 5) * 4) * 64 + (lny & 31);
#pragma unroll
        for (int r = 0; r < 16; ++r) { const int orow = (r & 3) + 8 * (r >> 2);
#pragma unroll
            for (int d0 = 0; d0 < 2; ++d0) stw[orow * 64 + d0 * 32] = (bf16_t)(cvtpk(ot[d0][r], 0.f) & 0xffffu); }
        LDS_WAIT();
        bf16_t* Ow = O + ((size_t)qb * 64 + qh * 32) * DM + head * 64;
#pragma unroll
        for (int i = 0; i < 4; ++i) { const int row = i * 8 + (lny >> 3), chn = lny & 7; const u32x4 v = *(const LAS u32x4*)(stg + row * 64 + chn * 8); *(u32x4*)(Ow + (size_t)row * DM + chn * 8) = v; }
    }
    ATT_WAIT_BAR(0);
}
#undef SBAR
}

#define XB_TMO      128
#define XB_XCNT(j)  (256  + 64 * (j))
#define XB_XSUB(j)  (1280 + 64 * (j))
#define XB_XGEN(j)  (2304 + 64 * (j))
#define XB_TOP      3328
#define XB_TOPGEN   3392
#define XB_LSUB(j)  (3456 + 64 * (j))
#define XB_LGEN(j)  (4480 + 64 * (j))
#define XCD_BAR_WORDS 5504
#define XB_SPIN_CAP (1u << 18)
__device__ __forceinline__ unsigned xb_ld(unsigned* p)              { return __hip_atomic_load(p, __ATOMIC_RELAXED, __HIP_MEMORY_SCOPE_AGENT); }
__device__ __forceinline__ unsigned xb_add(unsigned* p, unsigned v) { return __hip_atomic_fetch_add(p, v, __ATOMIC_RELAXED, __HIP_MEMORY_SCOPE_AGENT); }
__device__ __forceinline__ unsigned xb_xcc_id() { return (unsigned)__builtin_amdgcn_s_getreg((3 << 11) | 20) & 0xFu; }
#define XB_SPIN(cond, bar) do { unsigned _sp = 0; while (cond) { __builtin_amdgcn_s_sleep(1); \
    if ((++_sp & 255u) == 0u) { if (xb_ld(&(bar)[XB_TMO])) break; if (_sp > XB_SPIN_CAP) { atomicAdd(&(bar)[XB_TMO], 1u); break; } } } } while (0)
struct XcdBarrier { unsigned* bar; unsigned x; volatile LAS unsigned* st; };
__device__ __forceinline__ XcdBarrier xcd_barrier_post(unsigned* bar, volatile LAS unsigned* st) {
    XcdBarrier b; b.bar = bar; b.x = xb_xcc_id(); b.st = st;
    if (threadIdx.x == 0) { st[2] = xb_add(&bar[XB_XCNT(b.x)], 1u); st[4] = b.x; }
    return b;
}
__device__ __forceinline__ void xcd_barrier_complete(unsigned* bar, unsigned x, unsigned& nloc, unsigned& nx, unsigned& uniform) {
    const unsigned G = gridDim.x * gridDim.y * gridDim.z;
    unsigned sum, cnt, mine, sp = 0u, uni;
    for (;;) {
        sum = 0u; cnt = 0u; mine = 0u; uni = 1u;
#pragma unroll
        for (unsigned j = 0; j < 16; ++j) { const unsigned c = xb_ld(&bar[XB_XCNT(j)]); sum += c; cnt += (c > 0u) ? 1u : 0u; mine = (j == x) ? c : mine;
            if (j < 8u ? (c != 32u) : (c != 0u)) uni = 0u; }
        if (sum == G) break;
        __builtin_amdgcn_s_sleep(1);
        if ((++sp & 255u) == 0u) { if (xb_ld(&bar[XB_TMO])) break; if (sp > XB_SPIN_CAP) { atomicAdd(&bar[XB_TMO], 1u); break; } }
    }
    nloc = mine > 0u ? mine : 1u; nx = cnt > 0u ? cnt : 1u;
    uniform = (uni != 0u && sum == G && G == 256u) ? 1u : 0u;
}
__device__ __forceinline__ void xcd_barrier(const XcdBarrier& b) {
    asm volatile("s_waitcnt vmcnt(0)" ::: "memory");
    __syncthreads();
    if (threadIdx.x == 0) {
        unsigned* bar = b.bar;
        __builtin_amdgcn_s_waitcnt(0);
        unsigned nloc = b.st[0], nx = b.st[1];
        if (nloc == 0u) { unsigned uf; xcd_barrier_complete(bar, b.x, nloc, nx, uf); b.st[0] = nloc; b.st[1] = nx; b.st[3] = uf; }
        const unsigned old = xb_add(&bar[XB_XSUB(b.x)], 1u);
        const unsigned gen = old / nloc;
        if (old + 1u == (gen + 1u) * nloc) {
            __builtin_amdgcn_fence(__ATOMIC_RELEASE, "agent");
            asm volatile("s_waitcnt vmcnt(0)" ::: "memory");
            const unsigned og = xb_add(&bar[XB_TOP], 1u);
            const unsigned tg = og / nx;
            if (og + 1u == (tg + 1u) * nx) xb_add(&bar[XB_TOPGEN], 1u);
            else XB_SPIN(xb_ld(&bar[XB_TOPGEN]) == tg, bar);
            __builtin_amdgcn_fence(__ATOMIC_ACQUIRE, "agent");
            xb_add(&bar[XB_XGEN(b.x)], 1u);
            asm volatile("s_waitcnt vmcnt(0)" ::: "memory");
        } else {
            XB_SPIN(xb_ld(&bar[XB_XGEN(b.x)]) == gen, bar);
            __builtin_amdgcn_fence(__ATOMIC_ACQUIRE, "agent");
            asm volatile("s_waitcnt vmcnt(0)" ::: "memory");
        }
    }
    __syncthreads();
}

__device__ __forceinline__ void xcd_local_barrier(const XcdBarrier& b) {
    asm volatile("s_waitcnt vmcnt(0)" ::: "memory");
    __syncthreads();
    if (threadIdx.x == 0) {
        unsigned* bar = b.bar;
        __builtin_amdgcn_s_waitcnt(0);
        const unsigned nloc = b.st[0];
        const unsigned old = xb_add(&bar[XB_LSUB(b.x)], 1u);
        const unsigned gen = old / nloc;
        if (old + 1u == (gen + 1u) * nloc) xb_add(&bar[XB_LGEN(b.x)], 1u);
        else XB_SPIN(xb_ld(&bar[XB_LGEN(b.x)]) == gen, bar);
        __builtin_amdgcn_fence(__ATOMIC_ACQUIRE, "agent");
        asm volatile("s_waitcnt vmcnt(0)" ::: "memory");
    }
    __syncthreads();
}

struct Args {
    const float *x, *c, *norm_gain, *w_ada, *b_ada, *w_a_in, *conv_w, *w_a_out, *w_qg, *q_gain, *w_o, *kv_norm_gain, *w_ada_kv, *b_ada_kv, *w_kv, *k_gain, *cmp_pe, *cmp_w1, *cmp_w2, *w_mlp1, *w_mlp2;
    float* out; unsigned char* ws; int ph_lo, ph_hi;
};

__device__ __forceinline__ void transpose_item(const float* W, int ldn, int srccol, int nvalid, int k0, bf16_t* WT, int Kd, int drow0, LAS float* scr, int lane) {
    if (nvalid == 32) {
        f32x4 t[8];
#pragma unroll
        for (int i = 0; i < 8; ++i) t[i] = __builtin_nontemporal_load((const f32x4*)(W + (size_t)(k0 + 8 * i + (lane >> 3)) * ldn + srccol + (lane & 7) * 4));
#pragma unroll
        for (int i = 0; i < 8; ++i) { LAS float* d = scr + (8 * i + (lane >> 3)) * 33 + (lane & 7) * 4; d[0] = t[i][0]; d[1] = t[i][1]; d[2] = t[i][2]; d[3] = t[i][3]; }
    } else {
#pragma unroll 8
        for (int i = 0; i < 32; ++i) { const int kk = 2 * i + (lane >> 5), n = lane & 31; scr[kk * 33 + n] = (n < nvalid) ? W[(size_t)(k0 + kk) * ldn + srccol + n] : 0.f; }
    }
    LDS_WAIT(); asm volatile("" ::: "memory");
    const int ch = lane & 7;
#pragma unroll
    for (int j = 0; j < 4; ++j) { const int n = (lane >> 3) + 8 * j; const LAS float* s = scr + (8 * ch) * 33 + n;
        u32x4 o; o.x = cvtpk(s[0 * 33], s[1 * 33]); o.y = cvtpk(s[2 * 33], s[3 * 33]); o.z = cvtpk(s[4 * 33], s[5 * 33]); o.w = cvtpk(s[6 * 33], s[7 * 33]);
        *(u32x4*)(WT + (size_t)(drow0 + n) * Kd + k0 + 8 * ch) = o; }
    LDS_WAIT(); asm volatile("" ::: "memory");
}
__device__ __forceinline__ int perm_head_cols(int d) { const int t = d >> 8, p = d & 255; return 256 * t + 64 * ((p >> 5) & 3) + 32 * (p >> 7) + (p & 31); }

constexpr int TI_AIN = 1536, TI_AOUT = 512, TI_M1 = 2048, TI_M2 = 2048, TI_KV = 768, TI_QG = 640, TI_O = 512, TI_C1 = 256, TI_C2 = 8;
constexpr int TI_TOTAL = TI_AIN + TI_AOUT + 2 * TI_M1 + 2 * TI_M2 + TI_KV + TI_QG + TI_O + 2 * TI_C1 + 2 * TI_C2;

__device__ __forceinline__ void p0_item(const Args& a, int it, LAS float* scr, int lane) {
    unsigned char* ws = a.ws;
    int r = it;
    if (r < TI_AIN) { const int kb = r / 96, nb = r % 96, d = 32 * nb; int src;
        if (d < 1024) src = d; else { const int t = (d - 1024) >> 8, p = (d - 1024) & 255; src = (p < 128) ? (1024 + 128 * t + p) : (2048 + 128 * t + (p - 128)); }
        transpose_item(a.w_a_in, 3072, src, 32, 64 * kb, (bf16_t*)(ws + WS_WAIN), 1024, d, scr, lane); return; }
    r -= TI_AIN;
    if (r < TI_AOUT) { const int kb = r / 32, nb = r % 32; transpose_item(a.w_a_out, 1024, 32 * nb, 32, 64 * kb, (bf16_t*)(ws + WS_WAOUT), 1024, 32 * nb, scr, lane); return; }
    r -= TI_AOUT;
    if (r < 2 * TI_M1) { const int L = r / TI_M1, q = r % TI_M1, kb = q / 128, nb = q % 128;
        transpose_item(a.w_mlp1 + (size_t)L * DM * FF, FF, 32 * nb, 32, 64 * kb, (bf16_t*)(ws + WS_WM1) + (size_t)L * FF * DM, DM, 32 * nb, scr, lane); return; }
    r -= 2 * TI_M1;
    if (r < 2 * TI_M2) { const int L = r / TI_M2, q = r % TI_M2, kb = q / 32, nb = q % 32;
        transpose_item(a.w_mlp2 + (size_t)L * FF * DM, DM, 32 * nb, 32, 64 * kb, (bf16_t*)(ws + WS_WM2) + (size_t)L * DM * FF, FF, 32 * nb, scr, lane); return; }
    r -= 2 * TI_M2;
    if (r < TI_KV) { const int kb = r / 48, nb = r % 48, d = 32 * nb;
        transpose_item(a.w_kv, 1536, perm_head_cols(d), 32, 64 * kb, (bf16_t*)(ws + WS_WKVQ), DM, d, scr, lane); return; }
    r -= TI_KV;
    if (r < TI_QG) { const int kb = r / 40, nb = r % 40, d = 32 * nb; int src, nv = 32;
        if (d < 1024) src = perm_head_cols(d); else { const int p = d - 1024; src = 1024 + p; nv = 48 - p; nv = nv < 0 ? 0 : (nv > 32 ? 32 : nv); if (nv == 0) src = 0; }
        transpose_item(a.w_qg, 1072, src, nv, 64 * kb, (bf16_t*)(ws + WS_WKVQ), DM, 1536 + d, scr, lane); return; }
    r -= TI_QG;
    if (r < TI_O) { const int kb = r / 32, nb = r % 32; transpose_item(a.w_o, 1024, 32 * nb, 32, 64 * kb, (bf16_t*)(ws + WS_WO), 1024, 32 * nb, scr, lane); return; }
    r -= TI_O;
    if (r < 2 * TI_C1) { const int kv = r / TI_C1, q = r % TI_C1, kb = q / 8, nb = q % 8;
        transpose_item(a.cmp_w1 + (size_t)kv * 2048 * 256, 256, 32 * nb, 32, 64 * kb, (bf16_t*)(ws + WS_WC1) + (size_t)kv * 256 * 2048, 2048, 32 * nb, scr, lane); return; }
    r -= 2 * TI_C1;
    { const int kv = r / TI_C2, q = r % TI_C2, kb = q / 2, nb = q % 2;
        transpose_item(a.cmp_w2 + (size_t)kv * 256 * 64, 64, 32 * nb, 32, 64 * kb, (bf16_t*)(ws + WS_WC2) + (size_t)kv * 64 * 256, 256, 32 * nb, scr, lane); }
}

__device__ __forceinline__ void p0_mods(const Args& a, LAS unsigned char* lds, int vblk, int G) {
    LAS float* cact = (LAS float*)lds;
    LAS float* red = (LAS float*)(lds + 32768);
    const int tid = threadIdx.x, lane = tid & 63, wave = tid >> 6;
    bool have = false;
    for (int u = vblk; u < 224; u += G) {
        if (!have) { for (int i = tid; i < 8 * DM; i += 512) { const float cv = a.c[i]; cact[i] = cv / (1.0f + __expf(-cv)); } have = true; }
        __syncthreads();
        const int col = u * 64 + lane;
        const float* W; const float* bias; float* dst; int N, c0;
        if (col < 6144) { W = a.w_ada; bias = a.b_ada; dst = (float*)(a.ws + WS_MOD0); N = 6144; c0 = col; }
        else if (col < 12288) { W = a.w_ada + (size_t)DM * 6144; bias = a.b_ada + 6144; dst = (float*)(a.ws + WS_MOD1); N = 6144; c0 = col - 6144; }
        else { W = a.w_ada_kv; bias = a.b_ada_kv; dst = (float*)(a.ws + WS_MODKV); N = 2048; c0 = col - 12288; }
        float acc[8];
#pragma unroll
        for (int b = 0; b < 8; ++b) acc[b] = 0.f;
        const float* wp = W + (size_t)(wave * 128) * N + c0;
        const LAS float* cp = cact + wave * 128;
#pragma unroll 8
        for (int k = 0; k < 128; ++k) { const float w = __builtin_nontemporal_load(wp + (size_t)k * N);
#pragma unroll
            for (int b = 0; b < 8; ++b) acc[b] += w * cp[b * DM + k]; }
#pragma unroll
        for (int b = 0; b < 8; ++b) red[(wave * 8 + b) * 64 + lane] = acc[b];
        __syncthreads();
        { const int b = wave; float sacc = bias[c0];
#pragma unroll
          for (int w = 0; w < 8; ++w) sacc += red[(w * 8 + b) * 64 + lane];
          dst[(size_t)b * N + c0] = sacc; }
        __syncthreads();
    }
    __syncthreads();
}

__device__ __forceinline__ void p1_norm_row2(const Args& a, int m0, int lane) {
    const int b = m0 >> 11;
    const float* mod0 = (const float*)(a.ws + WS_MOD0) + (size_t)b * 6144;
    const f32x4* xr = (const f32x4*)(a.x + (size_t)m0 * DM) + lane;
    f32x4 v[2][4]; float s0 = 0.f, s1 = 0.f;
#pragma unroll
    for (int j = 0; j < 4; ++j) { v[0][j] = __builtin_nontemporal_load(xr + 64 * j); v[1][j] = __builtin_nontemporal_load(xr + 256 + 64 * j); }
#pragma unroll
    for (int j = 0; j < 4; ++j) { s0 += (v[0][j][0] * v[0][j][0] + v[0][j][1] * v[0][j][1]) + (v[0][j][2] * v[0][j][2] + v[0][j][3] * v[0][j][3]);
                                  s1 += (v[1][j][0] * v[1][j][0] + v[1][j][1] * v[1][j][1]) + (v[1][j][2] * v[1][j][2] + v[1][j][3] * v[1][j][3]); }
#pragma unroll
    for (int o = 1; o < 64; o <<= 1) { s0 += __shfl_xor(s0, o); s1 += __shfl_xor(s1, o); }
    const float r0 = rsqrtf(s0 * (1.0f / DM) + EPS), r1 = rsqrtf(s1 * (1.0f / DM) + EPS);
    u32x2* o8 = (u32x2*)((bf16_t*)(a.ws + WS_A2) + (size_t)m0 * DM) + lane;
#pragma unroll
    for (int j = 0; j < 4; ++j) { const int col = 4 * lane + 256 * j;
        const f32x4 gn = *(const f32x4*)(a.norm_gain + col), sh = *(const f32x4*)(mod0 + col), sc = *(const f32x4*)(mod0 + 1024 + col) + 1.0f;
        const f32x4 h0 = (v[0][j] * r0 * gn) * sc + sh, h1 = (v[1][j] * r1 * gn) * sc + sh;
        u32x2 w; w.x = cvtpk(h0[0], h0[1]); w.y = cvtpk(h0[2], h0[3]); o8[64 * j] = w;
        w.x = cvtpk(h1[0], h1[1]); w.y = cvtpk(h1[2], h1[3]); o8[256 + 64 * j] = w; }
}
__device__ __forceinline__ void p1_norm_stream(const Args& a, int wv, LAS unsigned char* wbuf, int lane) {
    const int mbase = 8 * wv, b = mbase >> 11;
    const float* mod0 = (const float*)(a.ws + WS_MOD0) + (size_t)b * 6144;
    const float* xb = a.x + (size_t)mbase * DM + 4 * lane;
#define P1_ISSUE(it_) do { _Pragma("unroll") for (int j = 0; j < 8; ++j) \
        __builtin_amdgcn_global_load_lds((const unsigned*)(xb + (size_t)(2 * (it_)) * DM + j * 256), (LAS unsigned*)(wbuf + ((it_) & 1) * 8192 + j * 1024), 16, 0, 2); } while (0)
    asm volatile("s_waitcnt lgkmcnt(0)" ::: "memory");
    P1_ISSUE(0);
    f32x4 ga[4], sh[4];
#pragma unroll
    for (int j = 0; j < 4; ++j) { const int col = 4 * lane + 256 * j;
        ga[j] = *(const f32x4*)(a.norm_gain + col) * (*(const f32x4*)(mod0 + 1024 + col) + 1.0f); sh[j] = *(const f32x4*)(mod0 + col); }
    asm volatile("" : "+v"(ga[0]), "+v"(ga[1]), "+v"(ga[2]), "+v"(ga[3]), "+v"(sh[0]), "+v"(sh[1]), "+v"(sh[2]), "+v"(sh[3]));
#pragma unroll
    for (int it = 0; it < 4; ++it) {
        if (it + 1 < 4) { asm volatile("s_waitcnt lgkmcnt(0)" ::: "memory"); P1_ISSUE(it + 1); asm volatile("s_waitcnt vmcnt(8)" ::: "memory"); }
        else asm volatile("s_waitcnt vmcnt(0)" ::: "memory");
        const LAS unsigned char* bp = wbuf + (it & 1) * 8192 + lane * 16;
        f32x4 v[2][4]; float s0 = 0.f, s1 = 0.f;
#pragma unroll
        for (int j = 0; j < 4; ++j) { v[0][j] = *(const LAS f32x4*)(bp + j * 1024); v[1][j] = *(const LAS f32x4*)(bp + (4 + j) * 1024); }
#pragma unroll
        for (int j = 0; j < 4; ++j) { s0 += (v[0][j][0] * v[0][j][0] + v[0][j][1] * v[0][j][1]) + (v[0][j][2] * v[0][j][2] + v[0][j][3] * v[0][j][3]);
                                      s1 += (v[1][j][0] * v[1][j][0] + v[1][j][1] * v[1][j][1]) + (v[1][j][2] * v[1][j][2] + v[1][j][3] * v[1][j][3]); }
#pragma unroll
        for (int o = 1; o < 64; o <<= 1) { s0 += __shfl_xor(s0, o); s1 += __shfl_xor(s1, o); }
        const float r0 = rsqrtf(s0 * (1.0f / DM) + EPS), r1 = rsqrtf(s1 * (1.0f / DM) + EPS);
        u32x2* o8 = (u32x2*)((bf16_t*)(a.ws + WS_A2) + (size_t)(mbase + 2 * it) * DM) + lane;
#pragma unroll
        for (int j = 0; j < 4; ++j) {
            const f32x4 h0 = (v[0][j] * r0) * ga[j] + sh[j], h1 = (v[1][j] * r1) * ga[j] + sh[j];
            u32x2 w; w.x = cvtpk(h0[0], h0[1]); w.y = cvtpk(h0[2], h0[3]); o8[64 * j] = w;
            w.x = cvtpk(h1[0], h1[1]); w.y = cvtpk(h1[2], h1[3]); o8[256 + 64 * j] = w; }
    }
#undef P1_ISSUE
}
__device__ __forceinline__ void p1_bias_task(const bf16_t* Wt, int n0, const float* shift, int shift_stride, float* bias, int bias_stride, int lane) {
    const int r = lane & 15, kq = lane >> 4;
    const bf16_t* wp = Wt + (size_t)(n0 + r) * DM + 8 * kq;
    const float* sp = shift + (size_t)(r & 7) * shift_stride + 8 * kq;
    f32x4 acc = (f32x4){0.f, 0.f, 0.f, 0.f};
#pragma unroll 8
    for (int k0 = 0; k0 < DM; k0 += 32) {
        const bf16x8 bf = *(const bf16x8*)(wp + k0);
        const f32x4 s0 = *(const f32x4*)(sp + k0), s1 = *(const f32x4*)(sp + k0 + 4);
        u32x4 aw; aw.x = cvtpk(s0[0], s0[1]); aw.y = cvtpk(s0[2], s0[3]); aw.z = cvtpk(s1[0], s1[1]); aw.w = cvtpk(s1[2], s1[3]);
        if (r >= 8) aw = (u32x4){0u, 0u, 0u, 0u};
        acc = __builtin_amdgcn_mfma_f32_16x16x32_bf16(__builtin_bit_cast(bf16x8, aw), bf, acc, 0, 0, 0);
    }
    if (kq < 2) {
#pragma unroll
        for (int e = 0; e < 4; ++e) bias[(size_t)(4 * kq + e) * bias_stride + n0 + r] = acc[e];
    }
}
__device__ __forceinline__ void p1_pebias(const Args& a, int idx, int lane) {
    const int kv = idx >> 8;
    const bf16_t* wrow = (const bf16_t*)(a.ws + WS_WC1) + (size_t)idx * 2048;
    const float* pe = a.cmp_pe + (size_t)kv * 2048;
    float d = 0.f;
#pragma unroll
    for (int j = 0; j < 4; ++j) { const int k = (lane + 64 * j) * 8; const u32x4 w = *(const u32x4*)(wrow + k); const f32x4 p0 = *(const f32x4*)(pe + k), p1 = *(const f32x4*)(pe + k + 4);
        d += p0[0] * bf_lo(w.x) + p0[1] * bf_hi(w.x) + p0[2] * bf_lo(w.y) + p0[3] * bf_hi(w.y) + p1[0] * bf_lo(w.z) + p1[1] * bf_hi(w.z) + p1[2] * bf_lo(w.w) + p1[3] * bf_hi(w.w); }
    d = wave_sum(d);
    if (lane == 0) ((float*)(a.ws + WS_PEB))[idx] = d;
}

__device__ __forceinline__ void unpack8(const u32x4 w, float (&f)[8]) { f[0] = bf_lo(w.x); f[1] = bf_hi(w.x); f[2] = bf_lo(w.y); f[3] = bf_hi(w.y); f[4] = bf_lo(w.z); f[5] = bf_hi(w.z); f[6] = bf_lo(w.w); f[7] = bf_hi(w.w); }
__device__ __forceinline__ void p3_conv(const Args& a, int gtid, int nthreads) {
    for (int it0 = gtid; it0 < 128 * 2048; it0 += nthreads) {
        const int pass = it0 / nthreads, vt = it0 - pass * nthreads;
        const int it = (nthreads == 131072) ? ((vt >> 14) * 32768 + pass * 16384 + (vt & 16383)) : it0;
        const int cch = it & 127, rch = it >> 7, col = cch * 8, r0 = (rch * 8) & (SEQ - 1);
        unsigned char* slab = a.ws + WS_R + (size_t)((rch * 8) >> 11) * SLAB;
        const bf16_t* GB = (const bf16_t*)(slab + SO_GB); const bf16_t* V = (const bf16_t*)(slab + SO_V); bf16_t* Y = (bf16_t*)(slab + SO_Y);
        float w0[8], w1[8], w2[8];
        { const f32x4 t0 = *(const f32x4*)(a.conv_w + col), t1 = *(const f32x4*)(a.conv_w + col + 4); w0[0] = t0[0]; w0[1] = t0[1]; w0[2] = t0[2]; w0[3] = t0[3]; w0[4] = t1[0]; w0[5] = t1[1]; w0[6] = t1[2]; w0[7] = t1[3]; }
        { const f32x4 t0 = *(const f32x4*)(a.conv_w + 1024 + col), t1 = *(const f32x4*)(a.conv_w + 1024 + col + 4); w1[0] = t0[0]; w1[1] = t0[1]; w1[2] = t0[2]; w1[3] = t0[3]; w1[4] = t1[0]; w1[5] = t1[1]; w1[6] = t1[2]; w1[7] = t1[3]; }
        { const f32x4 t0 = *(const f32x4*)(a.conv_w + 2048 + col), t1 = *(const f32x4*)(a.conv_w + 2048 + col + 4); w2[0] = t0[0]; w2[1] = t0[1]; w2[2] = t0[2]; w2[3] = t0[3]; w2[4] = t1[0]; w2[5] = t1[1]; w2[6] = t1[2]; w2[7] = t1[3]; }
        float vm2[8], vm1[8];
        if ((r0 & (SEQ - 1)) != 0) { unpack8(*(const u32x4*)(V + (size_t)(r0 - 2) * DM + col), vm2); unpack8(*(const u32x4*)(V + (size_t)(r0 - 1) * DM + col), vm1); }
        else {
#pragma unroll
            for (int e = 0; e < 8; ++e) { vm2[e] = 0.f; vm1[e] = 0.f; } }
#pragma unroll
        for (int i = 0; i < 8; ++i) { float vc[8], gb[8], y[8];
            unpack8(*(const u32x4*)(V + (size_t)(r0 + i) * DM + col), vc); unpack8(*(const u32x4*)(GB + (size_t)(r0 + i) * DM + col), gb);
#pragma unroll
            for (int e = 0; e < 8; ++e) { y[e] = gb[e] * (w2[e] * vc[e] + w1[e] * vm1[e] + w0[e] * vm2[e]); vm2[e] = vm1[e]; vm1[e] = vc[e]; }
            u32x4 w; w.x = cvtpk(y[0], y[1]); w.y = cvtpk(y[2], y[3]); w.z = cvtpk(y[4], y[5]); w.w = cvtpk(y[6], y[7]);
            *(u32x4*)(Y + (size_t)(r0 + i) * DM + col) = w; }
    }
}

__device__ __forceinline__ float gelu_tanh(float x) {
    const float z = 0.7978845608028654f * (x + 0.044715f * x * x * x);
    const float e = __builtin_amdgcn_exp2f(z * 2.8853900817779268f);
    const float th = 1.0f - 2.0f / (e + 1.0f);
    return 0.5f * x * (1.0f + th);
}
constexpr int C_CH = 2064;
constexpr int C_RB0 = 68608;
constexpr int C_HOFF = C_RB0, C_HROW = 528;
__device__ __forceinline__ void p8_unit(const Args& a, int u, LAS unsigned char* lds) {
    const int tid = threadIdx.x, lane = tid & 63, wid = __builtin_amdgcn_readfirstlane(tid >> 6), r = lane & 31, h = lane >> 5;
    const int kv = u >> 7, bg = (u >> 2) & 31, rq = u & 3;
    unsigned char* slab = a.ws + WS_R + (size_t)(bg >> 2) * SLAB;
    const bf16_t* src = (const bf16_t*)(slab + SO_KV) + ((size_t)(kv * 4 + (bg & 3)) * SEQ + 512 * rq) * 64;
    __syncthreads();
    { u32x4 v[8];
#pragma unroll
      for (int j = 0; j < 8; ++j) v[j] = *(const u32x4*)(src + (size_t)(tid + 512 * j) * 8);
      u32x4 vl = (u32x4){0u, 0u, 0u, 0u};
      if (tid < 128 && rq != 3) vl = *(const u32x4*)(src + (size_t)32 * 1024 + tid * 8);
#pragma unroll
      for (int j = 0; j < 8; ++j) { const int idx = tid + 512 * j; *(LAS u32x4*)(lds + (idx >> 7) * C_CH + (idx & 127) * 16) = v[j]; }
      if (tid < 128) *(LAS u32x4*)(lds + 32 * C_CH + tid * 16) = vl; }
    __syncthreads();
    f32x16 acc = f32x16{};
    const unsigned lds0 = (unsigned)(size_t)lds;
    const bf16_t* Wsrc = (const bf16_t*)(a.ws + WS_WC1) + (size_t)(kv * 256) * 2048;
    const int drow = 16 * wid + (lane >> 2);
    const bf16_t* dsrc0 = Wsrc + (size_t)drow * 2048 + 8 * ((lane & 3) ^ ((drow >> 2) & 3));
    const bf16_t* dsrc1 = dsrc0 + (size_t)128 * 2048;
    const unsigned ddst0 = lds0 + C_RB0 + wid * 1024, ddst1 = ddst0 + 8192;
    const int brow = 32 * wid + r;
    const unsigned boff = C_RB0 + brow * 64, bkey = (brow >> 2) & 3;
#define P8_DMA(stg) do { att::glds16(dsrc0 + 32 * (stg), (unsigned)__builtin_amdgcn_readfirstlane(ddst0 + ((stg) & 3) * 16384)); att::glds16(dsrc1 + 32 * (stg), (unsigned)__builtin_amdgcn_readfirstlane(ddst1 + ((stg) & 3) * 16384)); } while (0)
#define P8_STEP(stg, WAITN) do { asm volatile("s_waitcnt vmcnt(" #WAITN ") lgkmcnt(0)\n\ts_barrier" ::: "memory"); \
        if ((stg) + 3 < 64) P8_DMA((stg) + 3); \
        { const LAS unsigned char* bp = lds + boff + ((stg) & 3) * 16384; \
          const LAS unsigned char* ap = lds + (r + ((stg) >> 5)) * C_CH + ((32 * (stg)) & 1023) * 2 + 16 * h; \
          const bf16x8 a0 = *(const LAS bf16x8*)ap, a1 = *(const LAS bf16x8*)(ap + 32); \
          const bf16x8 b0 = *(const LAS bf16x8*)(bp + 16 * ((unsigned)h ^ bkey)), b1 = *(const LAS bf16x8*)(bp + 16 * ((unsigned)(2 + h) ^ bkey)); \
          acc = __builtin_amdgcn_mfma_f32_32x32x16_bf16(a0, b0, acc, 0, 0, 0); acc = __builtin_amdgcn_mfma_f32_32x32x16_bf16(a1, b1, acc, 0, 0, 0); } } while (0)
    P8_DMA(0); P8_DMA(1); P8_DMA(2);
    for (int s4 = 0; s4 < 60; s4 += 4) { P8_STEP(s4, 4); P8_STEP(s4 + 1, 4); P8_STEP(s4 + 2, 4); P8_STEP(s4 + 3, 4); }
    P8_STEP(60, 4); P8_STEP(61, 4); P8_STEP(62, 2); P8_STEP(63, 0);
    asm volatile("s_waitcnt lgkmcnt(0)\n\ts_barrier" ::: "memory");
#undef P8_DMA
#undef P8_STEP
    { const float pb = ((const float*)(a.ws + WS_PEB))[kv * 256 + 32 * wid + r];
      LAS bf16_t* H = (LAS bf16_t*)(lds + C_HOFF);
#pragma unroll
      for (int rg = 0; rg < 16; ++rg) { const int row = att::crow(rg, h); H[row * (C_HROW / 2) + 32 * wid + r] = (bf16_t)(cvtpk(gelu_tanh(acc[rg] + pb), 0.f) & 0xffffu); } }
    __syncthreads();
    if (wid == 0) {
        f32x16 o0 = f32x16{}, o1 = f32x16{};
        const bf16_t* W2 = (const bf16_t*)(a.ws + WS_WC2) + (size_t)kv * 64 * 256;
#pragma unroll
        for (int s = 0; s < 16; ++s) {
            const bf16x8 af = *(const LAS bf16x8*)(lds + C_HOFF + r * C_HROW + (16 * s + 8 * h) * 2);
            const bf16x8 b0 = *(const bf16x8*)(W2 + (size_t)r * 256 + 16 * s + 8 * h), b1 = *(const bf16x8*)(W2 + (size_t)(32 + r) * 256 + 16 * s + 8 * h);
            o0 = __builtin_amdgcn_mfma_f32_32x32x16_bf16(af, b0, o0, 0, 0, 0); o1 = __builtin_amdgcn_mfma_f32_32x32x16_bf16(af, b1, o1, 0, 0, 0);
        }
        const float gk0 = a.k_gain[r], gk1 = a.k_gain[32 + r];
        bf16_t* dst = (bf16_t*)(slab + (kv == 0 ? SO_KC : SO_VC)) + (size_t)(bg & 3) * 8192;
#pragma unroll
        for (int rg = 0; rg < 16; ++rg) { float v0 = o0[rg], v1 = o1[rg];
            if (kv == 0) { float ss = v0 * v0 + v1 * v1;
#pragma unroll
                for (int sft = 1; sft < 32; sft <<= 1) ss += __shfl_xor(ss, sft);
                const float rs = rsqrtf(ss * (1.0f / 64.0f) + EPS); v0 *= rs * gk0; v1 *= rs * gk1; }
            const int n = 32 * rq + att::crow(rg, h);
            if (n == 127) { v0 = 0.f; v1 = 0.f; }
            dst[n * 64 + r] = (bf16_t)(cvtpk(v0, 0.f) & 0xffffu); dst[n * 64 + 32 + r] = (bf16_t)(cvtpk(v1, 0.f) & 0xffffu); }
    }
}

__device__ __forceinline__ void p4_fixup(const Args& a, int pm) {
    const int tid = threadIdx.x;
    if (tid < 256) {
        const int rr = tid >> 7, cc = (tid & 127) * 8, pml = pm & 7, srow = pml * 256 + rr;
        unsigned char* slab = a.ws + WS_R + (size_t)(pm >> 3) * SLAB;
        const bf16_t* V = (const bf16_t*)(slab + SO_V); const bf16_t* GBH = (const bf16_t*)(slab + SO_GB) + (size_t)pml * 2 * DM; bf16_t* Y = (bf16_t*)(slab + SO_Y);
        float gb[8], v0[8], v1[8], v2[8], y[8];
        unpack8(*(const u32x4*)(GBH + (size_t)rr * DM + cc), gb);
        unpack8(*(const u32x4*)(V + (size_t)srow * DM + cc), v0);
        if (srow >= 1) unpack8(*(const u32x4*)(V + (size_t)(srow - 1) * DM + cc), v1); else {
#pragma unroll
            for (int e = 0; e < 8; ++e) v1[e] = 0.f; }
        if (srow >= 2) unpack8(*(const u32x4*)(V + (size_t)(srow - 2) * DM + cc), v2); else {
#pragma unroll
            for (int e = 0; e < 8; ++e) v2[e] = 0.f; }
#pragma unroll
        for (int e = 0; e < 8; ++e) y[e] = gb[e] * (a.conv_w[2 * DM + cc + e] * v0[e] + a.conv_w[DM + cc + e] * v1[e] + a.conv_w[cc + e] * v2[e]);
        u32x4 w; w.x = cvtpk(y[0], y[1]); w.y = cvtpk(y[2], y[3]); w.z = cvtpk(y[4], y[5]); w.w = cvtpk(y[6], y[7]);
        *(u32x4*)(Y + (size_t)srow * DM + cc) = w;
    }
}

__global__ void __launch_bounds__(NWAVES * 64, 2) yoco_fwd(Args args) {
    extern __shared__ __attribute__((aligned(16))) unsigned char lds_raw[];
    LAS unsigned char* lds = (LAS unsigned char*)lds_raw;
    const int tid = threadIdx.x, lane = tid & 63, wave = __builtin_amdgcn_readfirstlane(tid >> 6);
    const int G = gridDim.x, bx = blockIdx.x;
    int vcu = (G % 8 == 0) ? (bx % 8) * (G / 8) + bx / 8 : bx;
    int cid = bx;
    const int gw = vcu * NWAVES + wave, NGW = G * NWAVES;
    unsigned char* ws = args.ws;
    const int lo = args.ph_lo, hi = args.ph_hi;
    volatile LAS unsigned* MISC = (volatile LAS unsigned*)(lds + LDS_BYTES - 256);
    if (tid < 8) MISC[tid] = 0u;
    __syncthreads();
    XcdBarrier bar; bar.bar = (unsigned*)(ws + WS_BAR); bar.x = 0; bar.st = MISC;
    if (hi - lo > 1) bar = xcd_barrier_post((unsigned*)(ws + WS_BAR), MISC);
#define IN(k) (lo <= (k) && (k) < hi)
#define SEAM(k) do { if (IN(k) && IN((k) + 1)) xcd_barrier(bar); } while (0)
#define LSEAM(k) do { if (IN(k) && IN((k) + 1)) { if (local_ok) xcd_local_barrier(bar); else xcd_barrier(bar); } } while (0)
    bool local_ok = false;
    float* MOD0 = (float*)(ws + WS_MOD0); float* MOD1 = (float*)(ws + WS_MOD1); float* MODKV = (float*)(ws + WS_MODKV);
    float* SS1 = (float*)(ws + WS_SS1); float* SS2 = (float*)(ws + WS_SS2); float* SS3 = (float*)(ws + WS_SS3);
    bf16_t* A1 = (bf16_t*)(ws + WS_A1); bf16_t* A2 = (bf16_t*)(ws + WS_A2);
    bf16_t* HB = (bf16_t*)(ws + WS_H);

    if (IN(0)) {
        p0_mods(args, lds, vcu, G);
        LAS float* scr = (LAS float*)(lds + wave * 16384);
        for (int it = gw; it < TI_TOTAL; it += NGW) p0_item(args, it, scr, lane);
    }
    SEAM(0);
    if (IN(1)) {
        for (int wv = gw; wv < M_TOK / 8; wv += NGW) p1_norm_stream(args, wv, lds + wave * 16384, lane);
        asm volatile("s_waitcnt vmcnt(0) lgkmcnt(0)" ::: "memory");
        for (int it = gw; it < (2 * FF + NKVQ) / 16 + 512; it += NGW) {
            const int n = it * 16;
            if (n < FF) p1_bias_task((const bf16_t*)(ws + WS_WM1), n, MOD0 + 3072, 6144, (float*)(ws + WS_BM1L0), FF, lane);
            else if (n < 2 * FF) p1_bias_task((const bf16_t*)(ws + WS_WM1) + (size_t)FF * DM, n - FF, MOD1 + 3072, 6144, (float*)(ws + WS_BM1L1), FF, lane);
            else if (n < 2 * FF + 1536) p1_bias_task((const bf16_t*)(ws + WS_WKVQ), n - 2 * FF, MODKV, 2048, (float*)(ws + WS_BKVQ), NKVQ, lane);
            else if (n < 2 * FF + NKVQ) p1_bias_task((const bf16_t*)(ws + WS_WKVQ), n - 2 * FF, MOD1, 6144, (float*)(ws + WS_BKVQ), NKVQ, lane);
            else p1_pebias(args, it - (2 * FF + NKVQ) / 16, lane);
        }
    }
    SEAM(1);
    if (hi - lo > 1 && lo <= 1) {
        local_ok = MISC[3] != 0u;
        if (local_ok) { const int x = (int)MISC[4], rk = (int)MISC[2]; vcu = x * 32 + rk; cid = rk * 8 + x; }
    }
    if (IN(2)) {
        pg8::Gemm g{A2, A2, 1 << 30, (const bf16_t*)(ws + WS_WAIN), M_TOK, 3072, DM, (size_t)SEQ * DM * 2}; pg8::StaticOrder S; S.init_ain(G, cid);
        pg8::EpiAin E{ws + WS_R, args.conv_w, lds};
        pg8::gemm_phase(lds, g, S, E);
    }
    LSEAM(2);
    if (IN(4)) {
        pg8::Gemm g{(const bf16_t*)(ws + WS_R + SO_Y), (const bf16_t*)(ws + WS_R + SO_Y), 1 << 30, (const bf16_t*)(ws + WS_WAOUT), M_TOK, DM, DM, SLAB}; pg8::StaticOrder S; S.init(M_TOK, DM, G, cid);
        { pg8::Unit fu; for (int i = 0; S.next(i, fu); ++i) p4_fixup(args, fu.pm); asm volatile("s_waitcnt vmcnt(0)" ::: "memory"); __syncthreads(); }
        pg8::EpiRes<1, 0, 2> E{args.x, nullptr, MOD0 + 2048, 6144, args.norm_gain + 1024, MOD0 + 4096, 6144, A1, nullptr, nullptr, 0, nullptr, SS1, nullptr, nullptr, 0, lds};
        pg8::gemm_phase(lds, g, S, E);
    }
    LSEAM(4);
    if (IN(5)) {
        pg8::Gemm g{A1, A1, 1 << 30, (const bf16_t*)(ws + WS_WM1), M_TOK, FF, DM, (size_t)SEQ * DM * 2}; pg8::StaticOrder S; S.init(M_TOK, FF, G, cid);
        pg8::EpiMlp1 E{HB, (const float*)(ws + WS_BM1L0), SS1, lds};
        pg8::gemm_phase(lds, g, S, E);
    }
    LSEAM(5);
    if (IN(6)) {
        pg8::Gemm g{HB, HB, 1 << 30, (const bf16_t*)(ws + WS_WM2), M_TOK, DM, FF, (size_t)SEQ * FF * 2}; pg8::StaticOrder S; S.init(M_TOK, DM, G, cid);
        pg8::EpiRes<2, 2, 2> E{A1, nullptr, MOD0 + 5120, 6144, args.kv_norm_gain, MODKV + 1024, 2048, A1, args.norm_gain + 2048, MOD1 + 1024, 6144, A2, SS2, args.norm_gain + 1024, MOD0 + 4096, 6144, lds};
        pg8::gemm_phase(lds, g, S, E);
    }
    LSEAM(6);
    if (IN(7)) {
        pg8::Gemm g{A1, A2, 6, (const bf16_t*)(ws + WS_WKVQ), M_TOK, NKVQ, DM, (size_t)SEQ * DM * 2}; pg8::StaticOrder S; S.init(M_TOK, NKVQ, G, cid);
        pg8::EpiKVQ E{ws + WS_R, (const float*)(ws + WS_BKVQ), SS2, args.k_gain, args.q_gain, lds};
        pg8::gemm_phase(lds, g, S, E);
    }
    LSEAM(7);
    if (IN(8)) { for (int v = vcu; v < 256; v += G) { const int rk = v & 31; p8_unit(args, ((rk >> 4) << 7) | ((((v >> 5) << 2) | ((rk >> 2) & 3)) << 2) | (rk & 3), lds); } __syncthreads(); }
    LSEAM(8);
    if (IN(9)) {
        for (int v = vcu; v < 256; v += G) { const int bgp = v >> 3, s = v & 7;
            for (int i = 0; i < 4; ++i) { const int qb = (i == 0) ? s : (i == 1) ? 15 - s : (i == 2) ? 16 + s : 31 - s;
                att::attn_unit(bgp >> 2, bgp & 3, qb, ws + WS_R + (size_t)(bgp >> 2) * SLAB, lds); } }
    }
    LSEAM(9);
    if (IN(10)) {
        pg8::Gemm g{(const bf16_t*)(ws + WS_R + SO_O), (const bf16_t*)(ws + WS_R + SO_O), 1 << 30, (const bf16_t*)(ws + WS_WO), M_TOK, DM, DM, SLAB}; pg8::StaticOrder S; S.init(M_TOK, DM, G, cid);
        pg8::EpiRes<1, 2, 2> E{A2, nullptr, MOD1 + 2048, 6144, args.norm_gain + 3072, MOD1 + 4096, 6144, A1, nullptr, nullptr, 0, nullptr, SS3, args.norm_gain + 2048, MOD1 + 1024, 6144, lds};
        pg8::gemm_phase(lds, g, S, E);
    }
    LSEAM(10);
    if (IN(11)) {
        pg8::Gemm g{A1, A1, 1 << 30, (const bf16_t*)(ws + WS_WM1) + (size_t)FF * DM, M_TOK, FF, DM, (size_t)SEQ * DM * 2}; pg8::StaticOrder S; S.init(M_TOK, FF, G, cid);
        pg8::EpiMlp1 E{HB, (const float*)(ws + WS_BM1L1), SS3, lds};
        pg8::gemm_phase(lds, g, S, E);
    }
    LSEAM(11);
    if (IN(12)) {
        pg8::Gemm g{HB, HB, 1 << 30, (const bf16_t*)(ws + WS_WM2) + (size_t)DM * FF, M_TOK, DM, FF, (size_t)SEQ * FF * 2}; pg8::StaticOrder S; S.init(M_TOK, DM, G, cid);
        pg8::EpiRes<0, 2, 0> E{A1, args.out, MOD1 + 5120, 6144, nullptr, nullptr, 0, nullptr, nullptr, nullptr, 0, nullptr, nullptr, args.norm_gain + 3072, MOD1 + 4096, 6144, lds};
        pg8::gemm_phase(lds, g, S, E);
    }
#undef IN
#undef SEAM
}

extern "C" void kernel_launch(void* const* d_in, const int* in_sizes, int n_in, void* d_out, int out_size, void* d_ws, size_t ws_size, hipStream_t stream) {
    static int grid = 0;
    if (grid == 0) {
        if (n_in != 21 || in_sizes[0] != M_TOK * DM || out_size != M_TOK * DM || ws_size < WS_END) { fprintf(stderr, "kernel_launch: unexpected shapes (n_in %d, in0 %d, out %d, ws %zu); nothing launched\n", n_in, n_in > 0 ? in_sizes[0] : -1, out_size, ws_size); grid = -1; return; }
        int dev = 0, cus = 0, per_cu = 0;
        if (hipGetDevice(&dev) != hipSuccess || hipDeviceGetAttribute(&cus, hipDeviceAttributeMultiprocessorCount, dev) != hipSuccess) { grid = -1; return; }
        if (hipFuncSetAttribute((const void*)yoco_fwd, hipFuncAttributeMaxDynamicSharedMemorySize, LDS_BYTES) != hipSuccess) { fprintf(stderr, "kernel_launch: hipFuncSetAttribute failed\n"); grid = -1; return; }
        if (hipOccupancyMaxActiveBlocksPerMultiprocessor(&per_cu, (const void*)yoco_fwd, NWAVES * 64, LDS_BYTES) != hipSuccess || per_cu < 1) { fprintf(stderr, "kernel_launch: occupancy query says %d blocks per CU\n", per_cu); per_cu = 1; }
        (void)hipGetLastError();
        grid = cus;
        if (grid != 256) { fprintf(stderr, "kernel_launch: this build deals the w_a_in tiles to exactly 256 workgroups (device has %d CUs); nothing launched\n", cus); grid = -1; return; }
    }
    if (grid < 0) return;
    (void)hipMemsetAsync((char*)d_ws + WS_ZERO, 0, ZERO_BYTES, stream);
    Args a{};
    a.x = (const float*)d_in[0]; a.c = (const float*)d_in[1]; a.norm_gain = (const float*)d_in[2]; a.w_ada = (const float*)d_in[3]; a.b_ada = (const float*)d_in[4];
    a.w_a_in = (const float*)d_in[5]; a.conv_w = (const float*)d_in[6]; a.w_a_out = (const float*)d_in[7]; a.w_qg = (const float*)d_in[8]; a.q_gain = (const float*)d_in[9];
    a.w_o = (const float*)d_in[10]; a.kv_norm_gain = (const float*)d_in[11]; a.w_ada_kv = (const float*)d_in[12]; a.b_ada_kv = (const float*)d_in[13]; a.w_kv = (const float*)d_in[14];
    a.k_gain = (const float*)d_in[15]; a.cmp_pe = (const float*)d_in[16]; a.cmp_w1 = (const float*)d_in[17]; a.cmp_w2 = (const float*)d_in[18]; a.w_mlp1 = (const float*)d_in[19]; a.w_mlp2 = (const float*)d_in[20];
    a.out = (float*)d_out; a.ws = (unsigned char*)d_ws;
#if MK_N_LAUNCHES == 1
    a.ph_lo = 0; a.ph_hi = N_PHASES;
    void* kargs[] = {&a};
    hipError_t e = hipLaunchCooperativeKernel((const void*)yoco_fwd, dim3(grid), dim3(NWAVES * 64), kargs, LDS_BYTES, stream);
    if (e != hipSuccess) fprintf(stderr, "kernel_launch: cooperative launch failed: %s (grid %d)\n", hipGetErrorString(e), grid);
#else
    for (int p = 0; p < N_PHASES; ++p) { a.ph_lo = p; a.ph_hi = p + 1; hipLaunchKernelGGL(yoco_fwd, dim3(grid), dim3(NWAVES * 64), LDS_BYTES, stream, a); }
#endif
}
```

Baseline: 956.0 us.

## Fuse compressed-KV MLP into KVQ GEMM phase with per-batch ready counters

Phase 8's compressed-block MLP now runs as a GEMM inside phase 7 on otherwise idle workgroups. Those workgroups wait on per-batch ready counters set by the K/V tile epilogues, which removes a grid-wide seam when locality is available. The change also adds a custom KVQ tile schedule that skips MMAs for the half-width last N tile, and stages gains in LDS. Smaller tweaks use permlane swaps for row reductions, rcp intrinsics, register-cached top-k scores and an odd-tile attention loop. Together they add cross-workgroup spin synchronisation and a pre-transposed W2 copy built in phase 1.

```diff
diff --git a/kernel.hip b/kernel.hip
--- a/kernel.hip
+++ b/kernel.hip
@@ -29,7 +29,7 @@
 constexpr size_t WS_MOD0 = 0, WS_MOD1 = 196608, WS_MODKV = 393216;
 constexpr size_t WS_SS1 = 524288, WS_SS2 = 589824, WS_SS3 = 655360;
 constexpr size_t WS_BAR = 786432;
-constexpr size_t WS_BM1L0 = 1 * MiB, WS_BM1L1 = WS_BM1L0 + 131072, WS_BKVQ = WS_BM1L1 + 131072, WS_PEB = WS_BKVQ + 131072, WS_WC2 = WS_PEB + 4096;
+constexpr size_t WS_BM1L0 = 1 * MiB, WS_BM1L1 = WS_BM1L0 + 131072, WS_BKVQ = WS_BM1L1 + 131072, WS_PEB = WS_BKVQ + 131072, WS_WC2 = WS_PEB + 4096, WS_WC2T = 1 * MiB + 524288;
 constexpr size_t WS_WAIN = 2 * MiB, WS_WAOUT = 8 * MiB, WS_WM1 = 10 * MiB  , WS_WM2 = 26 * MiB  , WS_WKVQ = 42 * MiB, WS_WO = 48 * MiB, WS_WC1 = 50 * MiB;
 constexpr size_t WS_R = 56 * MiB;
 constexpr size_t SLAB = 16 * MiB;
@@ -52,20 +52,32 @@
 #define LDS_WAIT() asm volatile("s_waitcnt lgkmcnt(0)" ::: "memory")
 #define LAUNDER(x) asm volatile("" : "+v"(x))
 
+__device__ __forceinline__ float sum_rows4(float v) {
+    auto a = __builtin_amdgcn_permlane16_swap(__float_as_uint(v), __float_as_uint(v), false, false); v = __uint_as_float(a[0]) + __uint_as_float(a[1]);
+    auto b = __builtin_amdgcn_permlane32_swap(__float_as_uint(v), __float_as_uint(v), false, false); return __uint_as_float(b[0]) + __uint_as_float(b[1]);
+}
 namespace pg8 {
-constexpr int BM = 256, BK = 64, HALF = 128, HTB = HALF * BK * 2, STAGE_BYTES = 8 * HTB, NXCD = 8, WGM = 8, VEC_LDS = 131072;
+constexpr int BM = 256, BK = 64, HALF = 128, HTB = HALF * BK * 2, STAGE_BYTES = 8 * HTB, NXCD = 8, WGM = 8, VEC_LDS = 131072, GAIN_LDS = 135168;
 __host__ __device__ __forceinline__ int lds_byte(int r, int c) { const int st = (r >> 4) * 2 + (c >> 5), rr = r & 15, cc = c & 31, ob = rr * 64 + cc * 2; return st * 1024 + (ob ^ (((ob >> 9) & 1) << 5)); }
 __host__ __device__ __forceinline__ void stage_rc(int b, int& R, int& C) { const int st = b / 1024, sb = b % 1024, swz = sb ^ (((sb >> 9) & 1) << 5); R = (st >> 1) * 16 + swz / 64; C = (st & 1) * 32 + (swz % 64) / 2; }
 __host__ __device__ __forceinline__ int perm32(int rho) { const int n = rho >> 4, i = rho & 15; return 8 * (i >> 2) + 4 * n + (i & 3); }
 
 struct Unit { int pm, pn; };
-struct Gemm { const bf16_t* A; const bf16_t* A2; int pn_split; const bf16_t* Bt; int M, N, K; size_t abatch; };
+struct Gemm { const bf16_t* A; const bf16_t* A2; int pn_split; const bf16_t* Bt; int M, N, K; size_t abatch; int lda = 0; size_t ahstep = 0, atstep = 0; };
 
 struct StaticOrder {
     int nM, nN, nwg, G, c, ain;
     __device__ __forceinline__ void init(int M, int N, int G_, int c_) { nM = M / BM; nN = N / BM; nwg = nM * nN; G = G_; c = c_; ain = 0; }
+    __device__ __forceinline__ void init_kvq(int G_, int c_) { init(M_TOK, 2816, G_, c_); ain = 2; }
+    __device__ __forceinline__ void init_one(int pm_, int pn_) { nM = pm_; nN = pn_; nwg = 1; G = 1; c = 0; ain = 3; }
     __device__ __forceinline__ void init_ain(int G_, int c_) { init(M_TOK, 3072, G_, c_); ain = 1; }
     __device__ __forceinline__ bool next(int i, Unit& u) const {
+        if (ain == 2) { const int x = c & 7, rk = c >> 3;
+            if (rk < 24) { if (i >= 3) return false; const int idx = 24 * i + rk; u.pm = 8 * x + (idx & 7); u.pn = idx >> 3; return true; }
+            const int j = rk - 24;
+            if (i == 0) { u.pm = 8 * x + j; u.pn = 9; return true; }
+            if (j < 4 || i >= 3) return false; u.pm = 8 * x + 2 * (j - 4) + (i - 1); u.pn = 10; return true; }
+        if (ain == 3) { if (i >= 1) return false; u.pm = nM; u.pn = nN; return true; }
         if (ain) { if (i >= 3) return false; const int x = c & 7, rk = c >> 3, p = rk >> 3; u.pm = 8 * x + (rk & 7); u.pn = (i == 2) ? p : 4 + 2 * p + i; return true; }
         const long L = (long)i * G + c; if (L >= nwg) return false;
         int wgid = (int)L; { const int q = nwg / NXCD, r = nwg % NXCD, xcd = wgid % NXCD, off = wgid / NXCD; wgid = (xcd < r ? xcd * (q + 1) : r * (q + 1) + (xcd - r) * q) + off; }
@@ -81,10 +93,11 @@
     unsigned voffA[2], voffB[2];
 #pragma unroll
     for (int i = 0; i < 2; ++i) { int R, C; stage_rc(tid * 16 + i * 8192, R, C); const int Rb = Epi::PERM ? ((R & ~31) + perm32(R & 31)) : R;
-        voffA[i] = (unsigned)(R * K + C) * 2u; voffB[i] = (unsigned)(Rb * K + C) * 2u; }
+        voffA[i] = (unsigned)(R * (g.lda ? g.lda : K) + C) * 2u; voffB[i] = (unsigned)(Rb * K + C) * 2u; }
     const size_t kstep = (size_t)(BK * 2);
     const size_t hstep = (size_t)HALF * K * 2;
     const size_t tstep = 2 * hstep;
+    const size_t ahs = g.ahstep ? g.ahstep : hstep, ats = g.atstep ? g.atstep : tstep;
     const unsigned ldsw = (unsigned)wid * 1024u;
     const int aoff = lds_byte(wr * 64 + fr, fq * 8), boff = lds_byte(wc * 32 + fr, fq * 8);
 #define PG8_SA(b, h) (((b) * 2 + (h)) * HTB)
@@ -99,7 +112,7 @@
 #define PG8_WAIT_L(n) asm volatile("s_waitcnt lgkmcnt(" #n ")" ::: "memory")
 #define PG8_BAR __builtin_amdgcn_s_barrier()
 #define PG8_SCHED __builtin_amdgcn_sched_barrier(0)
-#define PG8_ABASE(u) ((const char*)((u).pn < g.pn_split ? g.A : g.A2) + (size_t)((u).pm >> 3) * g.abatch + (size_t)((u).pm & 7) * tstep)
+#define PG8_ABASE(u) ((const char*)((u).pn < g.pn_split ? g.A : g.A2) + (size_t)((u).pm >> 3) * g.abatch + (size_t)((u).pm & 7) * ats)
     Unit cur, nxt; int ui = 0;
     if (!S.next(0, cur)) return;
     f32x4 acc[2][2][4][2];
@@ -117,7 +130,7 @@
         __builtin_amdgcn_global_load_lds((const unsigned*)(E.vec_rows(u) + 4 * lane), (LAS unsigned*)(lds + VEC_LDS + (slot) * 2048), 16, 0, 0); \
         __builtin_amdgcn_global_load_lds((const unsigned*)(E.vec_cols(u) + 4 * lane), (LAS unsigned*)(lds + VEC_LDS + (slot) * 2048 + 1024), 16, 0, 0); } } while (0)
     PG8_VEC(cur, 0);
-    PG8_STAGE(PG8_SB(0, 0), cB, voffB); PG8_STAGE(PG8_SB(0, 1), cB + hstep, voffB); PG8_STAGE(PG8_SA(0, 0), cA, voffA); PG8_STAGE(PG8_SA(0, 1), cA + hstep, voffA);
+    PG8_STAGE(PG8_SB(0, 0), cB, voffB); PG8_STAGE(PG8_SB(0, 1), cB + hstep, voffB); PG8_STAGE(PG8_SA(0, 0), cA, voffA); PG8_STAGE(PG8_SA(0, 1), cA + ahs, voffA);
     if (wr == 1) PG8_BAR;
     PG8_WAIT_V(2); PG8_BAR;
     PG8_STAGE(PG8_SB(1, 0), cB + kstep, voffB); PG8_STAGE(PG8_SA(1, 0), cA + kstep, voffA); PG8_STAGE(PG8_SB(1, 1), cB + hstep + kstep, voffB);
@@ -125,19 +138,20 @@
     for (;;) {
         const bool has_next = S.next(ui + 1, nxt);
         const char* nA = has_next ? PG8_ABASE(nxt) : cA; const char* nB = has_next ? (const char*)g.Bt + (size_t)nxt.pn * tstep : cB;
+        const bool skipb1 = Epi::HALF_N_TILE >= 0 && cur.pn == Epi::HALF_N_TILE;
         for (int t = 0; t < nt; t += 2) {
             const bool last = (t == nt - 2);
             const char* a1 = cA + (size_t)(t + 1) * kstep;
             const char* a2 = last ? nA : cA + (size_t)(t + 2) * kstep; const char* b2 = last ? nB : cB + (size_t)(t + 2) * kstep;
             const char* a3 = a2 + kstep; const char* b3 = b2 + kstep;
-            PG8_LDB(B0, 0, 0); PG8_LDB(B1, 0, 1); PG8_SCHED; PG8_LDA(At, 0, 0); PG8_STAGE(PG8_SA(1, 1), a1 + hstep, voffA);
-            PG8_WAIT_V(8); PG8_WAIT_L(0); PG8_BAR; PG8_MMA(0, 0, At, B0); PG8_MMA(0, 1, At, B1); PG8_BAR; PG8_SCHED;
+            PG8_LDB(B0, 0, 0); PG8_LDB(B1, 0, 1); PG8_SCHED; PG8_LDA(At, 0, 0); PG8_STAGE(PG8_SA(1, 1), a1 + ahs, voffA);
+            PG8_WAIT_V(8); PG8_WAIT_L(0); PG8_BAR; PG8_MMA(0, 0, At, B0); if (!skipb1) PG8_MMA(0, 1, At, B1); PG8_BAR; PG8_SCHED;
             PG8_LDA(At, 0, 1); PG8_STAGE(PG8_SB(0, 0), b2, voffB); PG8_STAGE(PG8_SB(0, 1), b2 + hstep, voffB); PG8_STAGE(PG8_SA(0, 0), a2, voffA);
-            PG8_WAIT_V(8); PG8_WAIT_L(0); PG8_BAR; PG8_MMA(1, 0, At, B0); PG8_MMA(1, 1, At, B1); PG8_BAR; PG8_SCHED;
-            PG8_LDB(B0, 1, 0); PG8_LDB(B1, 1, 1); PG8_SCHED; PG8_LDA(At, 1, 0); PG8_STAGE(PG8_SA(0, 1), a2 + hstep, voffA);
-            PG8_WAIT_V(8); PG8_WAIT_L(0); PG8_BAR; PG8_MMA(0, 0, At, B0); PG8_MMA(0, 1, At, B1); PG8_BAR; PG8_SCHED;
+            PG8_WAIT_V(8); PG8_WAIT_L(0); PG8_BAR; PG8_MMA(1, 0, At, B0); if (!skipb1) PG8_MMA(1, 1, At, B1); PG8_BAR; PG8_SCHED;
+            PG8_LDB(B0, 1, 0); PG8_LDB(B1, 1, 1); PG8_SCHED; PG8_LDA(At, 1, 0); PG8_STAGE(PG8_SA(0, 1), a2 + ahs, voffA);
+            PG8_WAIT_V(8); PG8_WAIT_L(0); PG8_BAR; PG8_MMA(0, 0, At, B0); if (!skipb1) PG8_MMA(0, 1, At, B1); PG8_BAR; PG8_SCHED;
             PG8_LDA(At, 1, 1); PG8_STAGE(PG8_SB(1, 0), b3, voffB); PG8_STAGE(PG8_SB(1, 1), b3 + hstep, voffB); PG8_STAGE(PG8_SA(1, 0), a3, voffA);
-            PG8_WAIT_V(8); PG8_WAIT_L(0); PG8_BAR; PG8_MMA(1, 0, At, B0); PG8_MMA(1, 1, At, B1); PG8_BAR; PG8_SCHED;
+            PG8_WAIT_V(8); PG8_WAIT_L(0); PG8_BAR; PG8_MMA(1, 0, At, B0); if (!skipb1) PG8_MMA(1, 1, At, B1); PG8_BAR; PG8_SCHED;
         }
         if (wr == 0) PG8_BAR;
         E(acc, cur, wr, wc, fr, fq, ui & 1);
@@ -173,7 +187,7 @@
 typedef f32x4 Acc[2][2][4][2];
 
 struct EpiAin {
-    static constexpr bool PERM = true, HAS_VEC = false;
+    static constexpr bool PERM = true, HAS_VEC = false; static constexpr int HALF_N_TILE = -1;
     __device__ __forceinline__ const float* vec_rows(const Unit&) const { return nullptr; } __device__ __forceinline__ const float* vec_cols(const Unit&) const { return nullptr; }
     static constexpr bool HAS_PRE = false; struct Pre {};
     unsigned char* slab0;
@@ -244,7 +258,7 @@
 
 constexpr int RES_AUX = 2;
 template <int NA, int INM, int OUTM> struct EpiRes {
-    static constexpr bool PERM = true, HAS_VEC = false;
+    static constexpr bool PERM = true, HAS_VEC = false; static constexpr int HALF_N_TILE = -1;
     __device__ __forceinline__ const float* vec_rows(const Unit&) const { return nullptr; } __device__ __forceinline__ const float* vec_cols(const Unit&) const { return nullptr; }
     const void* xin; void* xout; const float* gate; int gate_stride;
     const float* gain0; const float* sc0; int sc0_stride; bf16_t* A0;
@@ -288,7 +302,7 @@
                         gv[bj][n] = *(const f32x4*)(gate + (size_t)b * gate_stride + c);
                         if (NA >= 1) a0[bj][n] = *(const f32x4*)(gain0 + c) * (*(const f32x4*)(sc0 + (size_t)b * sc0_stride + c) + 1.0f);
                         if (NA >= 2) a1[bj][n] = *(const f32x4*)(gain1 + c) * (*(const f32x4*)(sc1 + (size_t)b * sc1_stride + c) + 1.0f);
-                        if (INM == 2) { const f32x4 t = *(const f32x4*)(gain_in + c) * (*(const f32x4*)(sc_in + (size_t)b * sc_in_stride + c) + 1.0f); ia[bj][n] = (f32x4){1.0f / t[0], 1.0f / t[1], 1.0f / t[2], 1.0f / t[3]}; } }
+                        if (INM == 2) { const f32x4 t = *(const f32x4*)(gain_in + c) * (*(const f32x4*)(sc_in + (size_t)b * sc_in_stride + c) + 1.0f); ia[bj][n] = (f32x4){__builtin_amdgcn_rcpf(t[0]), __builtin_amdgcn_rcpf(t[1]), __builtin_amdgcn_rcpf(t[2]), __builtin_amdgcn_rcpf(t[3])}; } }
             }
             asm volatile("s_waitcnt vmcnt(0)\n\ts_barrier" ::: "memory");
             const LAS unsigned char* ldr = lds + (wr * 64 + fr) * ROWB;
@@ -312,13 +326,13 @@
                     if (NA >= 1) { ss += ((x0[0] * x0[0] + x0[1] * x0[1]) + (x0[2] * x0[2] + x0[3] * x0[3])) + ((x1[0] * x1[0] + x1[1] * x1[1]) + (x1[2] * x1[2] + x1[3] * x1[3]));
                         const f32x4 t0 = x0 * a0[bj][0], t1 = x1 * a0[bj][1]; u32x4 w; w.x = cvtpk(t0[0], t0[1]); w.y = cvtpk(t0[2], t0[3]); w.z = cvtpk(t1[0], t1[1]); w.w = cvtpk(t1[2], t1[3]); *(u32x4*)((A0 + o) + loff) = w; }
                     if (NA >= 2) { const f32x4 t0 = x0 * a1[bj][0], t1 = x1 * a1[bj][1]; u32x4 w; w.x = cvtpk(t0[0], t0[1]); w.y = cvtpk(t0[2], t0[3]); w.z = cvtpk(t1[0], t1[1]); w.w = cvtpk(t1[2], t1[3]); *(u32x4*)((A1 + o) + loff) = w; } }
-                if (NA >= 1) { ss += __shfl_xor(ss, 16); ss += __shfl_xor(ss, 32); if (fq == 0) unsafeAtomicAdd(sumsq + row, ss); } }
+                if (NA >= 1) { ss = sum_rows4(ss); if (fq == 0) unsafeAtomicAdd(sumsq + row, ss); } }
         }
     }
 };
 
 struct EpiMlp1 {
-    static constexpr bool PERM = true, HAS_VEC = true;
+    static constexpr bool PERM = true, HAS_VEC = true; static constexpr int HALF_N_TILE = -1;
     bf16_t* H; const float* bias; const float* sumsq; LAS unsigned char* lds;
     __device__ __forceinline__ const float* vec_rows(const Unit& u) const { return sumsq + (size_t)u.pm * BM; }
     __device__ __forceinline__ const float* vec_cols(const Unit& u) const { return bias + (size_t)(u.pm >> 3) * FF + (size_t)u.pn * BM; }
@@ -349,8 +363,9 @@
 };
 
 struct EpiKVQ {
-    static constexpr bool PERM = true, HAS_VEC = true;
+    static constexpr bool PERM = true, HAS_VEC = true; static constexpr int HALF_N_TILE = 10;
     unsigned char* slab0; const float* bias; const float* sumsq; const float* k_gain; const float* q_gain; LAS unsigned char* lds;
+    unsigned* rdy = nullptr;
     __device__ __forceinline__ const float* vec_rows(const Unit& u) const { return sumsq + (size_t)u.pm * BM; }
     __device__ __forceinline__ const float* vec_cols(const Unit& u) const { return bias + (size_t)(u.pm >> 3) * NKVQ + (size_t)u.pn * BM; }
     __device__ __forceinline__ void operator()(const Acc& acc, const Unit& u, int wr, int wc, int fr, int fq, int vslot) const {
@@ -386,11 +401,11 @@
         const bool is_q = pn >= 6;
         const bool do_norm = is_q || pn == 2 || pn == 4;
         f32x4 gn[2][2];
-        { const float* gp = is_q ? q_gain : (k_gain + (pn == 2 ? 64 : 128)); const float sc = is_q ? QSCALE : 1.0f;
+        { const LAS float* gp = (const LAS float*)(lds + GAIN_LDS) + (is_q ? 192 : (pn == 2 ? 64 : 128)); const float sc = is_q ? QSCALE : 1.0f;
 #pragma unroll
           for (int bj = 0; bj < 2; ++bj)
 #pragma unroll
-              for (int n = 0; n < 2; ++n) gn[bj][n] = do_norm ? *(const f32x4*)(gp + 32 * bj + 8 * fq + 4 * n) * sc : (f32x4){1.f, 1.f, 1.f, 1.f}; }
+              for (int n = 0; n < 2; ++n) gn[bj][n] = do_norm ? *(const LAS f32x4*)(gp + 32 * bj + 8 * fq + 4 * n) * sc : (f32x4){1.f, 1.f, 1.f, 1.f}; }
 #pragma unroll
         for (int ai = 0; ai < 2; ++ai)
 #pragma unroll
@@ -401,7 +416,7 @@
 #pragma unroll
                     for (int n = 0; n < 2; ++n) { v[bj][n] = acc[ai][bj][m][n] * rs + bv[bj][n]; const f32x4 t = v[bj][n]; ss += (t[0] * t[0] + t[1] * t[1]) + (t[2] * t[2] + t[3] * t[3]); }
                 float hs = 1.0f;
-                if (do_norm) { ss += __shfl_xor(ss, 16); ss += __shfl_xor(ss, 32); hs = rsqrtf(ss * (1.0f / 64.0f) + EPS); }
+                if (do_norm) { ss = sum_rows4(ss); hs = rsqrtf(ss * (1.0f / 64.0f) + EPS); }
                 bf16_t* rowp;
                 if (is_q) rowp = Q + (size_t)(row & (SEQ - 1)) * DM + ((pn - 6) * 4 + wc) * 64 + 8 * fq;
                 else rowp = KV + ((size_t)(pn * 4 + wc) * SEQ + (row & (SEQ - 1))) * 64 + 8 * fq;
@@ -409,6 +424,8 @@
                 for (int bj = 0; bj < 2; ++bj) { const f32x4 v0 = v[bj][0] * hs * gn[bj][0], v1 = v[bj][1] * hs * gn[bj][1];
                     u32x4 w; w.x = cvtpk(v0[0], v0[1]); w.y = cvtpk(v0[2], v0[3]); w.z = cvtpk(v1[0], v1[1]); w.w = cvtpk(v1[2], v1[3]);
                     *(u32x4*)(rowp + 32 * bj) = w; } }
+        if (rdy != nullptr && pn < 2) { asm volatile("s_waitcnt vmcnt(0)\n\ts_barrier" ::: "memory");
+            if (threadIdx.x == 0) __hip_atomic_fetch_add(rdy + 64 * pn, 1u, __ATOMIC_RELAXED, __HIP_MEMORY_SCOPE_AGENT); }
     }
 };
 }
@@ -549,7 +566,7 @@
   const lds_cptr shm3 = (lds_cptr)c.shm;
   const lds_cptr kp0 = shm3 + L_K + hi * 1024 + r32 * 16;
   const lds_cptr vp0 = shm3 + L_V + ((lane >> 4) & 1) * 32 + (lane & 3) * 8 + (4 * hi + ((lane & 15) >> 2)) * 64;
-  const int NTr = qb + 1, NT = NTr < 4 ? 4 : ((NTr + 1) & ~1);
+  const int NTr = qb + 1, NT = NTr < 4 ? 4 : NTr;
   #define WAIT_BAR(N) asm volatile("s_waitcnt vmcnt(" #N ") lgkmcnt(0)\n\ts_barrier":::"memory")
   #define TILE_OF(t) (((t) < NTr) ? (t) : qb)
   #define DMA_K(t, slotb) glds16(Kb + (size_t)TILE_OF(t) * 4096 + c.koff, (unsigned)__builtin_amdgcn_readfirstlane(c.kdst + (slotb)))
@@ -625,6 +642,9 @@
     }while(0)
   #define ENDW(tt) do{ if((tt)+3<NT){WAIT_BAR(2);} else if((tt)+2<NT){WAIT_BAR(1);} else {WAIT_BAR(0);} }while(0)
   int t=1;
+  if (NT & 1) {
+    STEP(pB0,pB1,pA0,pA1,1,(4<NT),(2<NT),(2<NT)); ENDW(1); RESC(); ROT();
+    pA0 = pB0; pA1 = pB1; t = 2; }
   for(;t+1<NT;t+=2){
     STEP(pB0,pB1,pA0,pA1,t,(t+3<NT),(t+1<NT),(t+1<NT));       ENDW(t);   RESC(); ROT();
     STEP(pA0,pA1,pB0,pB1,t+1,(t+4<NT),(t+2<NT),(t+2<NT));     ENDW(t+1); RESC(); ROT();
@@ -748,33 +768,27 @@
 #pragma unroll
         for (int jj = 0; jj < 4; ++jj) sj[jj] = SC[q * 33 + 4 * jg + jj];
         int rank[4] = {0, 0, 0, 0};
-        for (int i = 0; i < 32; ++i) { const float si = SC[q * 33 + i];
+        float sall[32];
+#pragma unroll
+        for (int i = 0; i < 32; ++i) sall[i] = SC[q * 33 + i];
+#pragma unroll
+        for (int i = 0; i < 32; ++i) { const float si = sall[i];
 #pragma unroll
             for (int jj = 0; jj < 4; ++jj) { const int j = 4 * jg + jj; rank[jj] += (si > sj[jj] || (si == sj[jj] && i < j)) ? 1 : 0; } }
 #pragma unroll
         for (int jj = 0; jj < 4; ++jj) nib |= (rank[jj] < 16 ? 1u : 0u) << jj;
         ((LAS unsigned char*)(shm + L_NIB))[q * 8 + jg] = (unsigned char)nib;
         ATT_WAIT_BAR(0);
-        if (tid < 64) { unsigned mk = 0u; int tq = tid; LAUNDER(tq);
-#pragma unroll
-            for (int k = 0; k < 8; ++k) mk |= (unsigned)((LAS unsigned char*)(shm + L_NIB))[tq * 8 + k] << (4 * k);
-            SEL[tq] = mk; }
-        ATT_WAIT_BAR(0);
-    } else {
-        if (tid < 64) SEL[tid] = (1u << (qb + 1)) - 1u;
-        ATT_WAIT_BAR(0);
     }
     int lnx = c.lane, qlx2 = c.ql; LAUNDER(lnx); LAUNDER(qlx2);
     LAS float* accp = (LAS float*)(shm + L_IA) + c.wid * 2048 + lnx;
 #pragma unroll
     for (int r = 0; r < 16; ++r) { accp[r * 64] = ot[0][r]; accp[(16 + r) * 64] = ot[1][r]; }
-    unsigned um = SEL[lnx];
-#pragma unroll
-    for (int sft = 1; sft < 64; sft <<= 1) um |= (unsigned)__shfl_xor((int)um, sft);
-    um = (unsigned)__builtin_amdgcn_readfirstlane((int)um);
-    um &= (qb == 31) ? 0xffffffffu : ((1u << (qb + 1)) - 1u);
-    const unsigned msel = SEL[qlx2];
-    (void)um;
+    unsigned msel = (qb == 31) ? 0xffffffffu : ((1u << (qb + 1)) - 1u);
+    if (two) { const u32x2 nb = *(const LAS u32x2*)(shm + L_NIB + qlx2 * 8); unsigned mk = 0u;
+#pragma unroll
+        for (int k = 0; k < 4; ++k) { mk |= ((nb.x >> (8 * k)) & 15u) << (4 * k); mk |= ((nb.y >> (8 * k)) & 15u) << (16 + 4 * k); }
+        msel = mk; }
     {
         float l_sel; f32x16 osel[2];
         sel_stream<8>(c, KSb, VSb, qr, msel, qb, osel, l_sel);
@@ -832,6 +846,7 @@
 #define XB_LSUB(j)  (3456 + 64 * (j))
 #define XB_LGEN(j)  (4480 + 64 * (j))
 #define XCD_BAR_WORDS 5504
+#define XB_P8RDY(x) (28672 + 128 * (x))
 #define XB_SPIN_CAP (1u << 18)
 __device__ __forceinline__ unsigned xb_ld(unsigned* p)              { return __hip_atomic_load(p, __ATOMIC_RELAXED, __HIP_MEMORY_SCOPE_AGENT); }
 __device__ __forceinline__ unsigned xb_add(unsigned* p, unsigned v) { return __hip_atomic_fetch_add(p, v, __ATOMIC_RELAXED, __HIP_MEMORY_SCOPE_AGENT); }
@@ -1116,8 +1131,7 @@
 __device__ __forceinline__ float gelu_tanh(float x) {
     const float z = 0.7978845608028654f * (x + 0.044715f * x * x * x);
     const float e = __builtin_amdgcn_exp2f(z * 2.8853900817779268f);
-    const float th = 1.0f - 2.0f / (e + 1.0f);
-    return 0.5f * x * (1.0f + th);
+    return x - x * __builtin_amdgcn_rcpf(e + 1.0f);
 }
 constexpr int C_CH = 2064;
 constexpr int C_RB0 = 68608;
@@ -1188,6 +1202,130 @@
     }
 }
 
+__device__ __forceinline__ void p8_unit128(const Args& a, int kv, int b, int g, LAS unsigned char* lds) {
+    constexpr int STG = 24576, AOFF = 16384, HROW = 528, NS = 5;
+    const int tid = threadIdx.x, lane = tid & 63, wid = __builtin_amdgcn_readfirstlane(tid >> 6), r = lane & 31, h = lane >> 5;
+    unsigned char* slab = a.ws + WS_R + (size_t)b * SLAB;
+    const bf16_t* Asrc = (const bf16_t*)(slab + SO_KV) + (size_t)(kv * 4 + g) * SEQ * 64;
+    const bf16_t* Wsrc = (const bf16_t*)(a.ws + WS_WC1) + (size_t)(kv * 256) * 2048;
+    const unsigned lds0 = (unsigned)(size_t)lds;
+    const int drow = 16 * wid + (lane >> 2);
+    const int dpc = 8 * ((lane & 3) ^ ((drow >> 2) & 3));
+    const bf16_t* wsrc0 = Wsrc + (size_t)drow * 2048 + dpc;
+    const bf16_t* wsrc1 = wsrc0 + (size_t)128 * 2048;
+    const bf16_t* asrc = Asrc + (size_t)drow * 1024 + dpc;
+    const unsigned wdst = lds0 + wid * 1024;
+    const unsigned akey = (r >> 2) & 3, brow = 32 * wid + r, bkey = (brow >> 2) & 3;
+    f32x16 acc[4];
+#pragma unroll
+    for (int rb = 0; rb < 4; ++rb) acc[rb] = f32x16{};
+    asm volatile("s_waitcnt vmcnt(0) lgkmcnt(0)\n\ts_barrier" ::: "memory");
+#define P8B_DMA(stg, slot) do { const unsigned sb_ = wdst + (slot) * STG; \
+        att::glds16(wsrc0 + 32 * (stg), (unsigned)__builtin_amdgcn_readfirstlane(sb_)); att::glds16(wsrc1 + 32 * (stg), (unsigned)__builtin_amdgcn_readfirstlane(sb_ + 8192)); \
+        att::glds16(asrc + 32 * (stg), (unsigned)__builtin_amdgcn_readfirstlane(sb_ + AOFF)); } while (0)
+#define P8B_STEP(stg, slot, WAITN) do { asm volatile("s_waitcnt vmcnt(" #WAITN ") lgkmcnt(0)\n\ts_barrier" ::: "memory"); \
+        if ((stg) + 4 < 64) P8B_DMA((stg) + 4, ((slot) + 4) % NS); \
+        { const LAS unsigned char* sp = lds + (slot) * STG; const LAS unsigned char* bp = sp + brow * 64; \
+          const bf16x8 b0 = *(const LAS bf16x8*)(bp + 16 * ((unsigned)h ^ bkey)), b1 = *(const LAS bf16x8*)(bp + 16 * ((unsigned)(2 + h) ^ bkey)); \
+          _Pragma("unroll") for (int rb = 0; rb < 4; ++rb) { const LAS unsigned char* ap = sp + AOFF + (32 * rb + r) * 64; \
+              const bf16x8 a0 = *(const LAS bf16x8*)(ap + 16 * ((unsigned)h ^ akey)), a1 = *(const LAS bf16x8*)(ap + 16 * ((unsigned)(2 + h) ^ akey)); \
+              acc[rb] = __builtin_amdgcn_mfma_f32_32x32x16_bf16(a0, b0, acc[rb], 0, 0, 0); acc[rb] = __builtin_amdgcn_mfma_f32_32x32x16_bf16(a1, b1, acc[rb], 0, 0, 0); } } } while (0)
+    P8B_DMA(0, 0); P8B_DMA(1, 1); P8B_DMA(2, 2); P8B_DMA(3, 3);
+    for (int s5 = 0; s5 < 60; s5 += 5) { P8B_STEP(s5, 0, 9); P8B_STEP(s5 + 1, 1, 9); P8B_STEP(s5 + 2, 2, 9); P8B_STEP(s5 + 3, 3, 9); P8B_STEP(s5 + 4, 4, 9); }
+    P8B_STEP(60, 0, 9); P8B_STEP(61, 1, 6); P8B_STEP(62, 2, 3); P8B_STEP(63, 3, 0);
+    asm volatile("s_waitcnt lgkmcnt(0)\n\ts_barrier" ::: "memory");
+#undef P8B_DMA
+#undef P8B_STEP
+    { const float pb = ((const float*)(a.ws + WS_PEB))[kv * 256 + 32 * wid + r];
+      LAS bf16_t* H = (LAS bf16_t*)lds;
+#pragma unroll
+      for (int rb = 0; rb < 4; ++rb)
+#pragma unroll
+        for (int rg = 0; rg < 16; ++rg) { const int row = 32 * rb + att::crow(rg, h); H[row * (HROW / 2) + 32 * wid + r] = (bf16_t)(cvtpk(gelu_tanh(acc[rb][rg] + pb), 0.f) & 0xffffu); } }
+    __syncthreads();
+    if (wid < 4) {
+        f32x16 o0 = f32x16{}, o1 = f32x16{};
+        const bf16_t* W2 = (const bf16_t*)(a.ws + WS_WC2) + (size_t)kv * 64 * 256;
+#pragma unroll
+        for (int s = 0; s < 16; ++s) {
+            const bf16x8 af = *(const LAS bf16x8*)(lds + (32 * wid + r) * HROW + (16 * s + 8 * h) * 2);
+            const bf16x8 b0 = *(const bf16x8*)(W2 + (size_t)r * 256 + 16 * s + 8 * h), b1 = *(const bf16x8*)(W2 + (size_t)(32 + r) * 256 + 16 * s + 8 * h);
+            o0 = __builtin_amdgcn_mfma_f32_32x32x16_bf16(af, b0, o0, 0, 0, 0); o1 = __builtin_amdgcn_mfma_f32_32x32x16_bf16(af, b1, o1, 0, 0, 0);
+        }
+        const float gk0 = a.k_gain[r], gk1 = a.k_gain[32 + r];
+        bf16_t* dst = (bf16_t*)(slab + (kv == 0 ? SO_KC : SO_VC)) + (size_t)g * 8192;
+#pragma unroll
+        for (int rg = 0; rg < 16; ++rg) { float v0 = o0[rg], v1 = o1[rg];
+            if (kv == 0) { float ss = v0 * v0 + v1 * v1;
+#pragma unroll
+                for (int sft = 1; sft < 32; sft <<= 1) ss += __shfl_xor(ss, sft);
+                const float rs = rsqrtf(ss * (1.0f / 64.0f) + EPS); v0 *= rs * gk0; v1 *= rs * gk1; }
+            const int n = 32 * wid + att::crow(rg, h);
+            if (n == 127) { v0 = 0.f; v1 = 0.f; }
+            dst[n * 64 + r] = (bf16_t)(cvtpk(v0, 0.f) & 0xffffu); dst[n * 64 + 32 + r] = (bf16_t)(cvtpk(v1, 0.f) & 0xffffu); }
+    }
+    __syncthreads();
+}
+
+struct EpiCmp {
+    static constexpr bool PERM = true, HAS_VEC = false; static constexpr int HALF_N_TILE = -1;
+    __device__ __forceinline__ const float* vec_rows(const pg8::Unit&) const { return nullptr; } __device__ __forceinline__ const float* vec_cols(const pg8::Unit&) const { return nullptr; }
+    unsigned char* slab; const float* peb; const bf16_t* W2all; const float* k_gain; LAS unsigned char* lds;
+    __device__ __forceinline__ void operator()(const pg8::Acc& acc, const pg8::Unit& u, int wr, int wc, int fr, int fq, int vslot) const {
+        constexpr int HROW = 528;
+        const int kv = u.pn, gp = u.pm & 1;
+        const int tid = threadIdx.x, lane = tid & 63, wid = __builtin_amdgcn_readfirstlane(tid >> 6), r = lane & 31, h = lane >> 5;
+        f32x4 pq[2][2];
+#pragma unroll
+        for (int bj = 0; bj < 2; ++bj) { const int col0 = bj * pg8::HALF + wc * 32 + 8 * fq; pq[bj][0] = *(const f32x4*)(peb + kv * 256 + col0); pq[bj][1] = *(const f32x4*)(peb + kv * 256 + col0 + 4); }
+        const float gk0 = k_gain[r], gk1 = k_gain[32 + r];
+        asm volatile("s_waitcnt vmcnt(0)\n\ts_barrier" ::: "memory");
+#pragma unroll
+        for (int bj = 0; bj < 2; ++bj) { const int col0 = bj * pg8::HALF + wc * 32 + 8 * fq;
+            const f32x4 p0 = pq[bj][0], p1 = pq[bj][1];
+#pragma unroll
+            for (int ai = 0; ai < 2; ++ai)
+#pragma unroll
+                for (int m = 0; m < 4; ++m) { const int row = ai * pg8::HALF + wr * 64 + m * 16 + fr;
+                    const f32x4 v0 = acc[ai][bj][m][0] + p0, v1 = acc[ai][bj][m][1] + p1;
+                    u32x4 w; w.x = cvtpk(gelu_tanh(v0[0]), gelu_tanh(v0[1])); w.y = cvtpk(gelu_tanh(v0[2]), gelu_tanh(v0[3])); w.z = cvtpk(gelu_tanh(v1[0]), gelu_tanh(v1[1])); w.w = cvtpk(gelu_tanh(v1[2]), gelu_tanh(v1[3]));
+                    *(LAS u32x4*)(lds + row * HROW + col0 * 2) = w; } }
+        const bf16_t* W2 = W2all + (size_t)kv * 64 * 256;
+        bf16x8 wb[16][2];
+#pragma unroll
+        for (int s = 0; s < 16; ++s) { wb[s][0] = *(const bf16x8*)(W2 + ((size_t)(2 * s + h) * 64 + r) * 8); wb[s][1] = *(const bf16x8*)(W2 + ((size_t)(2 * s + h) * 64 + 32 + r) * 8); }
+        asm volatile("s_waitcnt lgkmcnt(0)\n\ts_barrier" ::: "memory");
+        f32x16 o0 = f32x16{}, o1 = f32x16{};
+#pragma unroll
+        for (int s = 0; s < 16; ++s) asm volatile("" : "+v"(wb[s][0]), "+v"(wb[s][1]));
+#pragma unroll
+        for (int s = 0; s < 16; ++s) {
+            const bf16x8 af = *(const LAS bf16x8*)(lds + (32 * wid + r) * HROW + (16 * s + 8 * h) * 2);
+            o0 = __builtin_amdgcn_mfma_f32_32x32x16_bf16(af, wb[s][0], o0, 0, 0, 0); o1 = __builtin_amdgcn_mfma_f32_32x32x16_bf16(af, wb[s][1], o1, 0, 0, 0);
+        }
+        const int g = 2 * gp + (wid >> 2);
+        bf16_t* dst = (bf16_t*)(slab + (kv == 0 ? SO_KC : SO_VC)) + (size_t)g * 8192;
+        if (kv == 0) {
+            float ss[16];
+#pragma unroll
+            for (int rg = 0; rg < 16; ++rg) ss[rg] = o0[rg] * o0[rg] + o1[rg] * o1[rg];
+#pragma unroll
+            for (int sft = 1; sft < 32; sft <<= 1) { float t_[16];
+#pragma unroll
+                for (int rg = 0; rg < 16; ++rg) t_[rg] = __shfl_xor(ss[rg], sft);
+#pragma unroll
+                for (int rg = 0; rg < 16; ++rg) ss[rg] += t_[rg]; }
+#pragma unroll
+            for (int rg = 0; rg < 16; ++rg) { const float rs = rsqrtf(ss[rg] * (1.0f / 64.0f) + EPS); o0[rg] *= rs * gk0; o1[rg] *= rs * gk1; }
+        }
+#pragma unroll
+        for (int rg = 0; rg < 16; ++rg) { float v0 = o0[rg], v1 = o1[rg];
+            const int n = 32 * (wid & 3) + att::crow(rg, h);
+            if (n == 127) { v0 = 0.f; v1 = 0.f; }
+            dst[n * 64 + r] = (bf16_t)(cvtpk(v0, 0.f) & 0xffffu); dst[n * 64 + 32 + r] = (bf16_t)(cvtpk(v1, 0.f) & 0xffffu); }
+    }
+};
+
 __device__ __forceinline__ void p4_fixup(const Args& a, int pm) {
     const int tid = threadIdx.x;
     if (tid < 256) {
@@ -1243,13 +1381,16 @@
     if (IN(1)) {
         for (int wv = gw; wv < M_TOK / 8; wv += NGW) p1_norm_stream(args, wv, lds + wave * 16384, lane);
         asm volatile("s_waitcnt vmcnt(0) lgkmcnt(0)" ::: "memory");
-        for (int it = gw; it < (2 * FF + NKVQ) / 16 + 512; it += NGW) {
+        for (int it = gw; it < (2 * FF + NKVQ) / 16 + 512 + 64; it += NGW) {
             const int n = it * 16;
             if (n < FF) p1_bias_task((const bf16_t*)(ws + WS_WM1), n, MOD0 + 3072, 6144, (float*)(ws + WS_BM1L0), FF, lane);
             else if (n < 2 * FF) p1_bias_task((const bf16_t*)(ws + WS_WM1) + (size_t)FF * DM, n - FF, MOD1 + 3072, 6144, (float*)(ws + WS_BM1L1), FF, lane);
             else if (n < 2 * FF + 1536) p1_bias_task((const bf16_t*)(ws + WS_WKVQ), n - 2 * FF, MODKV, 2048, (float*)(ws + WS_BKVQ), NKVQ, lane);
             else if (n < 2 * FF + NKVQ) p1_bias_task((const bf16_t*)(ws + WS_WKVQ), n - 2 * FF, MOD1, 6144, (float*)(ws + WS_BKVQ), NKVQ, lane);
-            else p1_pebias(args, it - (2 * FF + NKVQ) / 16, lane);
+            else if (it < (2 * FF + NKVQ) / 16 + 512) p1_pebias(args, it - (2 * FF + NKVQ) / 16, lane);
+            else { const int q = it - ((2 * FF + NKVQ) / 16 + 512), kv = q >> 5, ch = q & 31;
+                const u32x4 w = *(const u32x4*)((const bf16_t*)(ws + WS_WC2) + ((size_t)kv * 64 + lane) * 256 + 8 * ch);
+                *(u32x4*)((bf16_t*)(ws + WS_WC2T) + (((size_t)kv * 32 + ch) * 64 + lane) * 8) = w; }
         }
     }
     SEAM(1);
@@ -1283,13 +1424,24 @@
     }
     LSEAM(6);
     if (IN(7)) {
-        pg8::Gemm g{A1, A2, 6, (const bf16_t*)(ws + WS_WKVQ), M_TOK, NKVQ, DM, (size_t)SEQ * DM * 2}; pg8::StaticOrder S; S.init(M_TOK, NKVQ, G, cid);
-        pg8::EpiKVQ E{ws + WS_R, (const float*)(ws + WS_BKVQ), SS2, args.k_gain, args.q_gain, lds};
+        pg8::Gemm g{A1, A2, 6, (const bf16_t*)(ws + WS_WKVQ), M_TOK, NKVQ, DM, (size_t)SEQ * DM * 2}; pg8::StaticOrder S; S.init_kvq(G, cid);
+        unsigned* rdy = local_ok ? bar.bar + XB_P8RDY(vcu >> 5) : nullptr;
+        pg8::EpiKVQ E{ws + WS_R, (const float*)(ws + WS_BKVQ), SS2, args.k_gain, args.q_gain, lds, rdy};
+        if (wave == 0) __builtin_amdgcn_global_load_lds((const unsigned*)(lane < 48 ? args.k_gain + 4 * lane : args.q_gain + 4 * (lane - 48)), (LAS unsigned*)(lds + pg8::GAIN_LDS), 16, 0, 0);
         pg8::gemm_phase(lds, g, S, E);
+        if (local_ok && (vcu & 31) >= 24 && (vcu & 31) < 28) { const int j = (vcu & 31) - 24, kv = j >> 1, gp = j & 1;
+            if (threadIdx.x == 0) { XB_SPIN(xb_ld(&rdy[64 * kv]) < 8u, bar.bar); __builtin_amdgcn_fence(__ATOMIC_ACQUIRE, "agent"); asm volatile("s_waitcnt vmcnt(0)" ::: "memory"); }
+            __syncthreads();
+            unsigned char* slabx = ws + WS_R + (size_t)(vcu >> 5) * SLAB;
+            const bf16_t* A8 = (const bf16_t*)(slabx + SO_KV);
+            pg8::Gemm g8{A8, A8, 1 << 30, (const bf16_t*)(ws + WS_WC1), 256, 256, 2048, 0, 1024, (size_t)SEQ * 64 * 2, (size_t)SEQ * 64 * 2 * 2};
+            pg8::StaticOrder S8; S8.init_one(2 * kv + gp, kv);
+            EpiCmp E8{slabx, (const float*)(ws + WS_PEB), (const bf16_t*)(ws + WS_WC2T), args.k_gain, lds};
+            pg8::gemm_phase(lds, g8, S8, E8); }
     }
     LSEAM(7);
-    if (IN(8)) { for (int v = vcu; v < 256; v += G) { const int rk = v & 31; p8_unit(args, ((rk >> 4) << 7) | ((((v >> 5) << 2) | ((rk >> 2) & 3)) << 2) | (rk & 3), lds); } __syncthreads(); }
-    LSEAM(8);
+    if (IN(8) && !local_ok) { for (int v = vcu; v < 256; v += G) { const int rk = v & 31; p8_unit(args, ((rk >> 4) << 7) | ((((v >> 5) << 2) | ((rk >> 2) & 3)) << 2) | (rk & 3), lds); } __syncthreads(); }
+    if (!local_ok) LSEAM(8);
     if (IN(9)) {
         for (int v = vcu; v < 256; v += G) { const int bgp = v >> 3, s = v & 7;
             for (int i = 0; i < 4; ++i) { const int qb = (i == 0) ? s : (i == 1) ? 15 - s : (i == 2) ? 16 + s : 31 - s;
```

After: 923.7 us. 3.4% less time.
